# Kernel optimization log

Measured on AMD Instinct MI355X. Metric: run time of the kernel, lower is better.

The kernel has to match this reference:

```python
"""Hybrid bidirectional encoder trunk (1 layer) applied to two request groups with shared weights.

Per layer: RMSNorm -> one combined input projection whose columns are partitioned into
  [MLA q-latent | MLA kv-latent | MLA shared rotary key | dilated-attention q,k,v (3 groups) |
   memory cross-attention q | 3 branch gates]
three parallel token-mixer branches (multi-head latent attention, LongNet dilated sliding-window
attention with T5 relative bias, cross-attention into 256 memory tokens), each projected to D_MODEL,
merged by per-channel sigmoid gates, one output projection, residual add; then RMSNorm -> squared-ReLU
MLP -> residual add.  Final RMSNorm.

Inputs:  x_prompt (BATCH, SEQ, D_MODEL), x_sample (DEC_BATCH, DEC_SEQ, D_MODEL),
         mem_prompt (BATCH, 256, D_MODEL), mem_sample (DEC_BATCH, 256, D_MODEL), weights.
Outputs: (y_prompt (BATCH, SEQ, D_MODEL), y_sample (DEC_BATCH, DEC_SEQ, D_MODEL)).
"""
import jax, jax.numpy as jnp
from jax import lax
import numpy as np

D_MODEL = 2048
BATCH = 2
SEQ = 8192
DEPTH = 1
DEC_BATCH = 8
DEC_SEQ = 4096

N_MEM = 256
MLA_HEADS = 12
Q_LORA = 512
KV_LORA = 512
QK_NOPE = 128
QK_ROPE = 64
V_HEAD = 128
ROPE_THETA = 10000.0
DIL_PAIRS = ((128, 1), (512, 4), (2048, 16))
DIL_GROUPS = 3
DIL_HEADS_PER_GROUP = 4
DIL_HEADS = DIL_GROUPS * DIL_HEADS_PER_GROUP
DIL_HEAD_DIM = 128
X_HEADS = 4
X_HEAD_DIM = 256
NUM_BUCKETS = 32
MAX_DISTANCE = 1024
D_FF = 4 * D_MODEL
N_BRANCH = 3
Q_BLOCK = 128
EPS = 1e-6
NEG_INF = -1e30

SPLIT_SIZES = (Q_LORA, KV_LORA, QK_ROPE, 3 * DIL_HEADS * DIL_HEAD_DIM, X_HEADS * X_HEAD_DIM, N_BRANCH * D_MODEL)
D_IN = Q_LORA + KV_LORA + QK_ROPE + 3 * DIL_HEADS * DIL_HEAD_DIM + X_HEADS * X_HEAD_DIM + N_BRANCH * D_MODEL


def rms_norm(x, g):
    x32 = x.astype(jnp.float32)
    y = x32 * lax.rsqrt(jnp.mean(x32 * x32, axis=-1, keepdims=True) + EPS)
    return (y * g.astype(jnp.float32)).astype(x.dtype)


def apply_rope(x, pos):
    half = QK_ROPE // 2
    inv = 1.0 / (ROPE_THETA ** (jnp.arange(half, dtype=jnp.float32) / half))
    ang = pos.astype(jnp.float32)[:, None] * inv[None, :]
    cos = jnp.cos(ang)[:, None, :]
    sin = jnp.sin(ang)[:, None, :]
    x32 = x.astype(jnp.float32)
    x1, x2 = x32[..., :half], x32[..., half:]
    return jnp.concatenate([x1 * cos - x2 * sin, x2 * cos + x1 * sin], axis=-1).astype(x.dtype)


def t5_bucket(rel):
    nb = NUM_BUCKETS // 2
    ret = (rel > 0).astype(np.int32) * nb
    n = np.abs(rel)
    max_exact = nb // 2
    large = max_exact + (np.log(np.maximum(n, 1) / max_exact) / np.log(MAX_DISTANCE / max_exact)
                         * (nb - max_exact)).astype(np.int32)
    large = np.minimum(large, nb - 1)
    return (ret + np.where(n < max_exact, n, large)).astype(np.int32)


def mla_attention(c_q, c_kv, k_rope, pos, g_qn, w_uq, g_kvn, w_ukv):
    B, S, _ = c_q.shape
    q = (rms_norm(c_q, g_qn) @ w_uq).reshape(B, S, MLA_HEADS, QK_NOPE + QK_ROPE)
    q = jnp.concatenate([q[..., :QK_NOPE], apply_rope(q[..., QK_NOPE:], pos)], axis=-1)
    kv = (rms_norm(c_kv, g_kvn) @ w_ukv).reshape(B, S, MLA_HEADS, QK_NOPE + V_HEAD)
    k_nope, v = kv[..., :QK_NOPE], kv[..., QK_NOPE:]
    k_pe = jnp.broadcast_to(apply_rope(k_rope[:, :, None, :], pos), (B, S, MLA_HEADS, QK_ROPE))
    k = jnp.concatenate([k_nope, k_pe], axis=-1)
    scale = (QK_NOPE + QK_ROPE) ** -0.5

    def block(q0):
        qb = lax.dynamic_slice_in_dim(q, q0, Q_BLOCK, axis=1)
        logits = jnp.einsum('bqhd,bkhd->bhqk', qb, k).astype(jnp.float32) * scale
        p = jax.nn.softmax(logits, axis=-1)
        return jnp.einsum('bhqk,bkhd->bqhd', p.astype(v.dtype), v)

    out = lax.map(block, jnp.arange(S // Q_BLOCK) * Q_BLOCK)
    return out.transpose(1, 0, 2, 3, 4).reshape(B, S, MLA_HEADS * V_HEAD)


def dilated_attention(q, k, v, rel_bias):
    B, S = q.shape[0], q.shape[1]
    scale = DIL_HEAD_DIM ** -0.5
    groups = []
    for g, (w, r) in enumerate(DIL_PAIRS):
        n_side = (w // 2) // r
        offs = np.arange(-n_side, n_side + 1, dtype=np.int32) * r
        pad = n_side * r
        kp = jnp.pad(k[:, :, g], ((0, 0), (pad, pad), (0, 0), (0, 0)))
        vp = jnp.pad(v[:, :, g], ((0, 0), (pad, pad), (0, 0), (0, 0)))
        bias = rel_bias[t5_bucket(offs)][:, g * DIL_HEADS_PER_GROUP:(g + 1) * DIL_HEADS_PER_GROUP].T
        groups.append((offs, pad, q[:, :, g], kp, vp, bias.astype(jnp.float32)))

    def block(q0):
        i = q0 + jnp.arange(Q_BLOCK)
        outs, lses = [], []
        for offs, pad, qg, kp, vp, bias in groups:
            kpos = i[:, None] + offs[None, :]
            kb = jnp.take(kp, kpos + pad, axis=1)
            vb = jnp.take(vp, kpos + pad, axis=1)
            qb = lax.dynamic_slice_in_dim(qg, q0, Q_BLOCK, axis=1)
            logits = jnp.einsum('bqhd,bqkhd->bhqk', qb, kb).astype(jnp.float32) * scale
            logits = logits + bias[None, :, None, :]
            valid = (kpos >= 0) & (kpos < S)
            logits = jnp.where(valid[None, None], logits, NEG_INF)
            m = jnp.max(logits, axis=-1, keepdims=True)
            p = jnp.exp(logits - m)
            s = jnp.sum(p, axis=-1, keepdims=True)
            outs.append(jnp.einsum('bhqk,bqkhd->bqhd', (p / s).astype(vb.dtype), vb))
            lses.append((m + jnp.log(s))[..., 0])
        alpha = jax.nn.softmax(jnp.stack(lses, axis=-1), axis=-1).transpose(0, 2, 1, 3)
        out = sum(alpha[..., gi, None].astype(outs[gi].dtype) * outs[gi] for gi in range(DIL_GROUPS))
        return out

    out = lax.map(block, jnp.arange(S // Q_BLOCK) * Q_BLOCK)
    return out.transpose(1, 0, 2, 3, 4).reshape(B, S, DIL_HEADS_PER_GROUP * DIL_HEAD_DIM)


def memory_cross_attention(q, mem_n, w_mkv):
    B, S = q.shape[0], q.shape[1]
    kv = (mem_n @ w_mkv).reshape(B, mem_n.shape[1], 2, X_HEADS, X_HEAD_DIM)
    k, v = kv[:, :, 0], kv[:, :, 1]
    logits = jnp.einsum('bshd,bmhd->bhsm', q, k).astype(jnp.float32) * (X_HEAD_DIM ** -0.5)
    p = jax.nn.softmax(logits, axis=-1)
    out = jnp.einsum('bhsm,bmhd->bshd', p.astype(v.dtype), v)
    return out.reshape(B, S, X_HEADS * X_HEAD_DIM)


def encoder_layer(x, mem, pos, rel_bias, g_attn, w_in, g_qn, w_uq, g_kvn, w_ukv, g_mem, w_mkv,
                  w_b_mla, w_b_dil, w_b_mem, w_out, g_mlp, w_up, w_down):
    B, S, _ = x.shape
    h = rms_norm(x, g_attn)
    proj = h @ w_in
    cuts = np.cumsum(SPLIT_SIZES)[:-1].tolist()
    c_q, c_kv, k_rope, dil_qkv, x_q, gate_logits = jnp.split(proj, cuts, axis=-1)

    o_mla = mla_attention(c_q, c_kv, k_rope, pos, g_qn, w_uq, g_kvn, w_ukv)
    dil = dil_qkv.reshape(B, S, 3, DIL_GROUPS, DIL_HEADS_PER_GROUP, DIL_HEAD_DIM)
    o_dil = dilated_attention(dil[:, :, 0], dil[:, :, 1], dil[:, :, 2], rel_bias)
    o_mem = memory_cross_attention(x_q.reshape(B, S, X_HEADS, X_HEAD_DIM), rms_norm(mem, g_mem), w_mkv)

    gates = jax.nn.sigmoid(gate_logits.astype(jnp.float32)).astype(x.dtype).reshape(B, S, N_BRANCH, D_MODEL)
    merged = (gates[:, :, 0] * (o_mla @ w_b_mla)
              + gates[:, :, 1] * (o_dil @ w_b_dil)
              + gates[:, :, 2] * (o_mem @ w_b_mem))
    x = x + merged @ w_out
    h = rms_norm(x, g_mlp)
    x = x + jnp.square(jax.nn.relu(h @ w_up)) @ w_down
    return x


def encoder_trunk(x, mem, rel_bias, g_attn, w_in, g_qn, w_uq, g_kvn, w_ukv, g_mem, w_mkv,
                  w_b_mla, w_b_dil, w_b_mem, w_out, g_mlp, w_up, w_down, g_final):
    pos = jnp.arange(x.shape[1])
    for l in range(DEPTH):
        x = encoder_layer(x, mem, pos, rel_bias, g_attn[l], w_in[l], g_qn[l], w_uq[l], g_kvn[l], w_ukv[l],
                          g_mem[l], w_mkv[l], w_b_mla[l], w_b_dil[l], w_b_mem[l], w_out[l],
                          g_mlp[l], w_up[l], w_down[l])
    return rms_norm(x, g_final)


def setup_inputs(seed: int = 0) -> dict:
    key = jax.random.key(seed)
    ks = jax.random.split(key, 32)
    f32 = jnp.float32

    def w(k, fan_in, shape):
        return jax.random.normal(k, shape, f32) * (fan_in ** -0.5)

    def gain(k, shape):
        return 1.0 + 0.02 * jax.random.normal(k, shape, f32)

    L = DEPTH
    return {
        "x_prompt": jax.random.normal(ks[0], (BATCH, SEQ, D_MODEL), f32),
        "x_sample": jax.random.normal(ks[1], (DEC_BATCH, DEC_SEQ, D_MODEL), f32),
        "mem_prompt": jax.random.normal(ks[2], (BATCH, N_MEM, D_MODEL), f32),
        "mem_sample": jax.random.normal(ks[3], (DEC_BATCH, N_MEM, D_MODEL), f32),
        "rel_bias": 0.5 * jax.random.normal(ks[4], (NUM_BUCKETS, DIL_HEADS), f32),
        "g_attn": gain(ks[5], (L, D_MODEL)),
        "w_in": w(ks[6], D_MODEL, (L, D_MODEL, D_IN)),
        "g_q_norm": gain(ks[7], (L, Q_LORA)),
        "w_uq": w(ks[8], Q_LORA, (L, Q_LORA, MLA_HEADS * (QK_NOPE + QK_ROPE))),
        "g_kv_norm": gain(ks[9], (L, KV_LORA)),
        "w_ukv": w(ks[10], KV_LORA, (L, KV_LORA, MLA_HEADS * (QK_NOPE + V_HEAD))),
        "g_mem": gain(ks[11], (L, D_MODEL)),
        "w_mem_kv": w(ks[12], D_MODEL, (L, D_MODEL, 2 * X_HEADS * X_HEAD_DIM)),
        "w_b_mla": w(ks[13], MLA_HEADS * V_HEAD, (L, MLA_HEADS * V_HEAD, D_MODEL)),
        "w_b_dil": w(ks[14], DIL_HEADS_PER_GROUP * DIL_HEAD_DIM, (L, DIL_HEADS_PER_GROUP * DIL_HEAD_DIM, D_MODEL)),
        "w_b_mem": w(ks[15], X_HEADS * X_HEAD_DIM, (L, X_HEADS * X_HEAD_DIM, D_MODEL)),
        "w_out": w(ks[16], D_MODEL, (L, D_MODEL, D_MODEL)),
        "g_mlp": gain(ks[17], (L, D_MODEL)),
        "w_up": w(ks[18], D_MODEL, (L, D_MODEL, D_FF)),
        "w_down": w(ks[19], D_FF, (L, D_FF, D_MODEL)),
        "g_final": gain(ks[20], (D_MODEL,)),
    }


def reference(x_prompt, x_sample, mem_prompt, mem_sample, rel_bias, g_attn, w_in, g_q_norm, w_uq,
              g_kv_norm, w_ukv, g_mem, w_mem_kv, w_b_mla, w_b_dil, w_b_mem, w_out, g_mlp, w_up, w_down,
              g_final):
    y_prompt = encoder_trunk(x_prompt, mem_prompt, rel_bias, g_attn, w_in, g_q_norm, w_uq, g_kv_norm, w_ukv,
                             g_mem, w_mem_kv, w_b_mla, w_b_dil, w_b_mem, w_out, g_mlp, w_up, w_down, g_final)
    y_sample = encoder_trunk(x_sample, mem_sample, rel_bias, g_attn, w_in, g_q_norm, w_uq, g_kv_norm, w_ukv,
                             g_mem, w_mem_kv, w_b_mla, w_b_dil, w_b_mem, w_out, g_mlp, w_up, w_down, g_final)
    return (y_prompt, y_sample)
```

## Files before the change

kernel.hip:

```cpp
#include <hip/hip_runtime.h>
#include <hip/hip_cooperative_groups.h>
#include <cstdio>
#include <cstdint>
#include <cmath>
namespace cg = cooperative_groups;
#ifndef PH
#define PH 0xffff
#endif

#define LAS __attribute__((address_space(3)))
typedef unsigned short bf16_t;
typedef short bf16x8 __attribute__((ext_vector_type(8)));
typedef short s16x4 __attribute__((ext_vector_type(4)));
typedef float f32x4 __attribute__((ext_vector_type(4)));
typedef float f32x2 __attribute__((ext_vector_type(2)));
typedef float f32x16 __attribute__((ext_vector_type(16)));
typedef unsigned u32x4 __attribute__((ext_vector_type(4)));
typedef unsigned u32x2 __attribute__((ext_vector_type(2)));

constexpr int DM = 2048, MC = 8192, NCHUNK = 6, DFF = 8192;
constexpr int NPROJ = 13056;
constexpr int OFF_CQ = 0, OFF_CKV = 512, OFF_KR = 1024, OFF_DIL = 1280, OFF_XQ = 5888, OFF_GATE = 6912;
constexpr int NQ = 2304, NKV = 3072;
constexpr int NMEMROWS = 2560;
constexpr float EPS = 1e-6f;

constexpr size_t WS_CTL  = 0;
constexpr size_t WS_ROPE = 4096;
constexpr size_t WS_BIAS = WS_ROPE + (size_t)8192 * 32 * 8;
constexpr size_t WS_WIN  = WS_BIAS + 8192;
constexpr size_t WS_WUQ  = WS_WIN  + (size_t)NPROJ * 2048 * 2;
constexpr size_t WS_WUKV = WS_WUQ  + (size_t)NQ * 512 * 2;
constexpr size_t WS_WMKV = WS_WUKV + (size_t)NKV * 512 * 2;
constexpr size_t WS_WBM  = WS_WMKV + (size_t)2048 * 2048 * 2;
constexpr size_t WS_WBD  = WS_WBM  + (size_t)2048 * 1536 * 2;
constexpr size_t WS_WBX  = WS_WBD  + (size_t)2048 * 512 * 2;
constexpr size_t WS_WOUT = WS_WBX  + (size_t)2048 * 1024 * 2;
constexpr size_t WS_WUP  = WS_WOUT + (size_t)2048 * 2048 * 2;
constexpr size_t WS_WDN  = WS_WUP  + (size_t)8192 * 2048 * 2;
constexpr size_t WS_MEMN = WS_WDN  + (size_t)2048 * 8192 * 2;
constexpr size_t WS_MEMKV= WS_MEMN + (size_t)NMEMROWS * 2048 * 2;
constexpr size_t WS_H    = WS_MEMKV+ (size_t)NMEMROWS * 2048 * 2;
constexpr size_t WS_PROJ = WS_H    + (size_t)MC * 2048 * 2;
constexpr size_t WS_CQ   = WS_PROJ + (size_t)MC * NPROJ * 2;
constexpr size_t WS_CKV  = WS_CQ   + (size_t)MC * 512 * 2;
constexpr size_t WS_KPE  = WS_CKV  + (size_t)MC * 512 * 2;
constexpr size_t WS_Q    = WS_KPE  + (size_t)MC * 64 * 2;
constexpr size_t WS_KV   = WS_Q    + (size_t)MC * NQ * 2;
constexpr size_t WS_OMLA = WS_KV   + (size_t)MC * NKV * 2;
constexpr size_t WS_ODG  = WS_OMLA + (size_t)MC * 1536 * 2;
constexpr size_t WS_LSE  = WS_ODG  + (size_t)3 * MC * 512 * 4;
constexpr size_t WS_ODIL = WS_LSE  + (size_t)3 * MC * 4 * 4;
constexpr size_t WS_OMEM = WS_ODIL + (size_t)MC * 512 * 2;
constexpr size_t WS_TMP  = WS_OMEM + (size_t)MC * 1024 * 2;
constexpr size_t WS_MERG = WS_TMP  + (size_t)MC * 2048 * 4;
constexpr size_t WS_END  = WS_MERG + (size_t)MC * 2048 * 2;

constexpr int LDS_BYTES = 131072 + 1024;
constexpr int LDS_BIAS_OFF = 126976;

struct Params {
    const float* in[21]; float* out; unsigned char* ws;
    float inv[32];
    unsigned char bkt[3][132];
    int pad;
};

namespace pg8 {
constexpr int BM = 256, BK = 64, HALF = 128, HTB = HALF * BK * 2, STAGE_BYTES = 8 * HTB, NXCD = 8, WGM = 8;
__host__ __device__ __forceinline__ int lds_byte(int r, int c) { const int st = (r >> 4) * 2 + (c >> 5), rr = r & 15, cc = c & 31, ob = rr * 64 + cc * 2; return st * 1024 + (ob ^ (((ob >> 9) & 1) << 5)); }
__host__ __device__ __forceinline__ void stage_rc(int b, int& R, int& C) { const int st = b / 1024, sb = b % 1024, swz = sb ^ (((sb >> 9) & 1) << 5); R = (st >> 1) * 16 + swz / 64; C = (st & 1) * 32 + (swz % 64) / 2; }
__host__ __device__ __forceinline__ int perm32(int rho) { const int n = rho >> 4, i = rho & 15; return 8 * (i >> 2) + 4 * n + (i & 3); }
struct Unit { int pm, pn; };
struct Gemm { const bf16_t* A; const bf16_t* Bt; int M, N, K; };
struct StaticOrder {
    int nM, nN, nwg, G, c;
    __host__ __device__ void init(int M, int N, int G_, int c_) { nM = M / BM; nN = N / BM; nwg = nM * nN; G = G_; c = c_; }
    __host__ __device__ bool next(int i, Unit& u) const {
        const long L = (long)i * G + c; if (L >= nwg) return false;
        int wgid = (int)L; { const int q = nwg / NXCD, r = nwg % NXCD, xcd = wgid % NXCD, off = wgid / NXCD; wgid = (xcd < r ? xcd * (q + 1) : r * (q + 1) + (xcd - r) * q) + off; }
        const int nig = WGM * nN, gid = wgid / nig, fm = gid * WGM, gsz = (nM - fm) < WGM ? (nM - fm) : WGM;
        u.pm = fm + ((wgid % nig) % gsz); u.pn = (wgid % nig) / gsz; return true;
    }
};
__device__ __forceinline__ unsigned cvt_pk_bf16(float lo, float hi) { unsigned r; asm volatile("v_cvt_pk_bf16_f32 %0, %1, %2" : "=v"(r) : "v"(lo), "v"(hi)); return r; }
__device__ __forceinline__ u32x4 pack8(f32x4 v0, f32x4 v1) { u32x4 w; w.x = cvt_pk_bf16(v0[0], v0[1]); w.y = cvt_pk_bf16(v0[2], v0[3]); w.z = cvt_pk_bf16(v1[0], v1[1]); w.w = cvt_pk_bf16(v1[2], v1[3]); return w; }
__device__ __forceinline__ float bf2f(unsigned short h) { return __uint_as_float(((unsigned)h) << 16); }

template <int ACT  > struct EpiStore {
    static constexpr bool PERM = true;
    bf16_t* O; int ldc;
    __device__ __forceinline__ void operator()(const f32x4 (&acc)[2][2][4][2], const Unit& u, int wr, int wc, int fr, int fq) const {
        const int row0 = u.pm * BM + wr * 64 + fr, col0 = u.pn * BM + wc * 32 + 8 * fq;
#pragma unroll
        for (int ai = 0; ai < 2; ++ai)
#pragma unroll
            for (int m = 0; m < 4; ++m) { bf16_t* rowp = O + (size_t)(row0 + ai * HALF + m * 16) * ldc + col0;
#pragma unroll
                for (int bj = 0; bj < 2; ++bj) { f32x4 v0 = acc[ai][bj][m][0], v1 = acc[ai][bj][m][1];
                    if (ACT == 1) {
#pragma unroll
                        for (int e = 0; e < 4; ++e) { float a = fmaxf(v0[e], 0.f), b = fmaxf(v1[e], 0.f); v0[e] = a * a; v1[e] = b * b; } }
                    *(u32x4*)(rowp + bj * HALF) = pack8(v0, v1); } }
    }
};
struct EpiQRope {
    static constexpr bool PERM = true;
    bf16_t* Q; const f32x2* rope; int posmask;
    __device__ __forceinline__ void operator()(const f32x4 (&acc)[2][2][4][2], const Unit& u, int wr, int wc, int fr, int fq) const {
        const int row0 = u.pm * BM + wr * 64 + fr, col0 = u.pn * BM + wc * 32 + 8 * fq;
#pragma unroll
        for (int ai = 0; ai < 2; ++ai)
#pragma unroll
            for (int m = 0; m < 4; ++m) { const int row = row0 + ai * HALF + m * 16; const int pos = row & posmask;
#pragma unroll
                for (int bj = 0; bj < 2; ++bj) { const int c = col0 + bj * HALF; f32x4 v0 = acc[ai][bj][m][0], v1 = acc[ai][bj][m][1];
                    if (u.pn < 6) { const int h = c >> 7, d = c & 127; *(u32x4*)(Q + (size_t)row * NQ + h * 192 + d) = pack8(v0, v1); }
                    else { const int cc = c - 1536, h = cc >> 6, p = cc & 63, j = p >> 3; f32x4 o1, o2;
                        const f32x2* rp = rope + (size_t)pos * 32 + 4 * j;
#pragma unroll
                        for (int e = 0; e < 4; ++e) { const f32x2 cs = rp[e]; o1[e] = v0[e] * cs.x - v1[e] * cs.y; o2[e] = v1[e] * cs.x + v0[e] * cs.y; }
                        *(u32x4*)(Q + (size_t)row * NQ + h * 192 + 128 + p) = pack8(o1, o2); } } }
    }
};
template <int MODE  > struct EpiGate {
    static constexpr bool PERM = true;
    const bf16_t* gate; float* tmp; bf16_t* merged;
    __device__ __forceinline__ void operator()(const f32x4 (&acc)[2][2][4][2], const Unit& u, int wr, int wc, int fr, int fq) const {
        const int row0 = u.pm * BM + wr * 64 + fr, col0 = u.pn * BM + wc * 32 + 8 * fq;
#pragma unroll
        for (int ai = 0; ai < 2; ++ai)
#pragma unroll
            for (int m = 0; m < 4; ++m) { const int row = row0 + ai * HALF + m * 16;
#pragma unroll
                for (int bj = 0; bj < 2; ++bj) { const int c = col0 + bj * HALF;
                    const u32x4 gw = *(const u32x4*)(gate + (size_t)row * NPROJ + c);
                    f32x4 v0 = acc[ai][bj][m][0], v1 = acc[ai][bj][m][1];
#pragma unroll
                    for (int e = 0; e < 4; ++e) {
                        const unsigned w0 = gw[e >> 1], w1 = gw[2 + (e >> 1)];
                        const float g0 = __uint_as_float((e & 1) ? (w0 & 0xffff0000u) : (w0 << 16)), g1 = __uint_as_float((e & 1) ? (w1 & 0xffff0000u) : (w1 << 16));
                        v0[e] *= 1.f / (1.f + __expf(-g0)); v1[e] *= 1.f / (1.f + __expf(-g1)); }
                    float* tp = tmp + (size_t)row * DM + c;
                    if (MODE == 0) { *(f32x4*)tp = v0; *(f32x4*)(tp + 4) = v1; }
                    else { const f32x4 t0 = *(const f32x4*)tp, t1 = *(const f32x4*)(tp + 4); v0 += t0; v1 += t1;
                        if (MODE == 1) { *(f32x4*)tp = v0; *(f32x4*)(tp + 4) = v1; }
                        else *(u32x4*)(merged + (size_t)row * DM + c) = pack8(v0, v1); } } }
    }
};
struct EpiResid {
    static constexpr bool PERM = true;
    const float* base; float* out;
    __device__ __forceinline__ void operator()(const f32x4 (&acc)[2][2][4][2], const Unit& u, int wr, int wc, int fr, int fq) const {
        const int row0 = u.pm * BM + wr * 64 + fr, col0 = u.pn * BM + wc * 32 + 8 * fq;
#pragma unroll
        for (int ai = 0; ai < 2; ++ai)
#pragma unroll
            for (int m = 0; m < 4; ++m) { const size_t off = (size_t)(row0 + ai * HALF + m * 16) * DM + col0;
#pragma unroll
                for (int bj = 0; bj < 2; ++bj) { const f32x4 b0 = *(const f32x4*)(base + off + bj * HALF), b1 = *(const f32x4*)(base + off + bj * HALF + 4);
                    *(f32x4*)(out + off + bj * HALF) = b0 + acc[ai][bj][m][0]; *(f32x4*)(out + off + bj * HALF + 4) = b1 + acc[ai][bj][m][1]; } }
    }
};

template <class Epi>
__device__ __forceinline__ void gemm_phase(LAS unsigned char* lds, const Gemm g, const StaticOrder& S, const Epi& E) {
    int tid_ = threadIdx.x; asm volatile("" : "+v"(tid_));
    const int tid = tid_, wid = __builtin_amdgcn_readfirstlane(tid >> 6), lane = tid & 63, wr = wid >> 2, wc = wid & 3, fr = lane & 15, fq = lane >> 4;
    const int K = g.K, nt = K / BK;
    unsigned voffA[2], voffB[2];
#pragma unroll
    for (int i = 0; i < 2; ++i) { int R, C; stage_rc(tid * 16 + i * 8192, R, C); const int Rb = Epi::PERM ? ((R & ~31) + perm32(R & 31)) : R;
        voffA[i] = (unsigned)(R * K + C) * 2u; voffB[i] = (unsigned)(Rb * K + C) * 2u; }
    const size_t kstep = (size_t)(BK * 2);
    const size_t hstep = (size_t)HALF * K * 2;
    const size_t tstep = 2 * hstep;
    const unsigned ldsw = (unsigned)wid * 1024u;
    const int aoff = lds_byte(wr * 64 + fr, fq * 8), boff = lds_byte(wc * 32 + fr, fq * 8);
#define PG8_SA(b, h) (((b) * 2 + (h)) * HTB)
#define PG8_SB(b, h) ((4 + (b) * 2 + (h)) * HTB)
#define PG8_STAGE(bufoff, gbase, voff) do { _Pragma("unroll") for (int _i = 0; _i < 2; ++_i) \
        __builtin_amdgcn_global_load_lds((const unsigned*)((const char*)(gbase) + (voff)[_i]), (LAS unsigned*)(lds + (bufoff) + ldsw + _i * 8192), 16, 0, 0); } while (0)
#define PG8_LDA(dst, b, h) do { _Pragma("unroll") for (int m = 0; m < 4; ++m) _Pragma("unroll") for (int k = 0; k < 2; ++k) dst[m][k] = *(const LAS bf16x8*)(lds + PG8_SA(b, h) + aoff + m * 2048 + k * 1024); } while (0)
#define PG8_LDB(dst, b, h) do { _Pragma("unroll") for (int n = 0; n < 2; ++n) _Pragma("unroll") for (int k = 0; k < 2; ++k) dst[n][k] = *(const LAS bf16x8*)(lds + PG8_SB(b, h) + boff + n * 2048 + k * 1024); } while (0)
#define PG8_MMA(ai, bj, At, Bt) do { __builtin_amdgcn_s_setprio(1); _Pragma("unroll") for (int m = 0; m < 4; ++m) _Pragma("unroll") for (int n = 0; n < 2; ++n) _Pragma("unroll") for (int k = 0; k < 2; ++k) \
        acc[ai][bj][m][n] = __builtin_amdgcn_mfma_f32_16x16x32_bf16(Bt[n][k], At[m][k], acc[ai][bj][m][n], 0, 0, 0); __builtin_amdgcn_s_setprio(0); } while (0)
#define PG8_WAIT_V(n) asm volatile("s_waitcnt vmcnt(" #n ")" ::: "memory")
#define PG8_WAIT_L(n) asm volatile("s_waitcnt lgkmcnt(" #n ")" ::: "memory")
#define PG8_BAR __builtin_amdgcn_s_barrier()
#define PG8_SCHED __builtin_amdgcn_sched_barrier(0)
    Unit cur, nxt; int ui = 0;
    if (!S.next(0, cur)) return;
    f32x4 acc[2][2][4][2];
#pragma unroll
    for (int a = 0; a < 2; ++a)
#pragma unroll
        for (int b = 0; b < 2; ++b)
#pragma unroll
            for (int m = 0; m < 4; ++m)
#pragma unroll
                for (int n = 0; n < 2; ++n) acc[a][b][m][n] = (f32x4){0.f, 0.f, 0.f, 0.f};
    bf16x8 At[4][2], B0[2][2], B1[2][2];
    const char* cA = (const char*)g.A + (size_t)cur.pm * tstep; const char* cB = (const char*)g.Bt + (size_t)cur.pn * tstep;
    PG8_STAGE(PG8_SB(0, 0), cB, voffB); PG8_STAGE(PG8_SB(0, 1), cB + hstep, voffB); PG8_STAGE(PG8_SA(0, 0), cA, voffA); PG8_STAGE(PG8_SA(0, 1), cA + hstep, voffA);
    if (wr == 1) PG8_BAR;
    PG8_WAIT_V(2); PG8_BAR;
    PG8_STAGE(PG8_SB(1, 0), cB + kstep, voffB); PG8_STAGE(PG8_SA(1, 0), cA + kstep, voffA); PG8_STAGE(PG8_SB(1, 1), cB + hstep + kstep, voffB);
    PG8_WAIT_V(6); PG8_BAR;
    for (;;) {
        const bool has_next = S.next(ui + 1, nxt);
        const char* nA = has_next ? (const char*)g.A + (size_t)nxt.pm * tstep : cA; const char* nB = has_next ? (const char*)g.Bt + (size_t)nxt.pn * tstep : cB;
        for (int t = 0; t < nt; t += 2) {
            const bool last = (t == nt - 2);
            const char* a1 = cA + (size_t)(t + 1) * kstep;
            const char* a2 = last ? nA : cA + (size_t)(t + 2) * kstep; const char* b2 = last ? nB : cB + (size_t)(t + 2) * kstep;
            const char* a3 = a2 + kstep; const char* b3 = b2 + kstep;
            PG8_LDB(B0, 0, 0); PG8_LDB(B1, 0, 1); PG8_SCHED; PG8_LDA(At, 0, 0); PG8_STAGE(PG8_SA(1, 1), a1 + hstep, voffA);
            PG8_WAIT_V(8); PG8_WAIT_L(0); PG8_BAR; PG8_MMA(0, 0, At, B0); PG8_MMA(0, 1, At, B1); PG8_BAR; PG8_SCHED;
            PG8_LDA(At, 0, 1); PG8_STAGE(PG8_SB(0, 0), b2, voffB); PG8_STAGE(PG8_SB(0, 1), b2 + hstep, voffB); PG8_STAGE(PG8_SA(0, 0), a2, voffA);
            PG8_WAIT_V(8); PG8_WAIT_L(0); PG8_BAR; PG8_MMA(1, 0, At, B0); PG8_MMA(1, 1, At, B1); PG8_BAR; PG8_SCHED;
            PG8_LDB(B0, 1, 0); PG8_LDB(B1, 1, 1); PG8_SCHED; PG8_LDA(At, 1, 0); PG8_STAGE(PG8_SA(0, 1), a2 + hstep, voffA);
            PG8_WAIT_V(8); PG8_WAIT_L(0); PG8_BAR; PG8_MMA(0, 0, At, B0); PG8_MMA(0, 1, At, B1); PG8_BAR; PG8_SCHED;
            PG8_LDA(At, 1, 1); PG8_STAGE(PG8_SB(1, 0), b3, voffB); PG8_STAGE(PG8_SB(1, 1), b3 + hstep, voffB); PG8_STAGE(PG8_SA(1, 0), a3, voffA);
            PG8_WAIT_V(8); PG8_WAIT_L(0); PG8_BAR; PG8_MMA(1, 0, At, B0); PG8_MMA(1, 1, At, B1); PG8_BAR; PG8_SCHED;
        }
        if (wr == 0) PG8_BAR;
        E(acc, cur, wr, wc, fr, fq);
        if (!has_next) break;
#pragma unroll
        for (int a = 0; a < 2; ++a)
#pragma unroll
            for (int b = 0; b < 2; ++b)
#pragma unroll
                for (int m = 0; m < 4; ++m)
#pragma unroll
                    for (int n = 0; n < 2; ++n) acc[a][b][m][n] = (f32x4){0.f, 0.f, 0.f, 0.f};
        cur = nxt; cA = nA; cB = nB; ++ui;
        if (wr == 1) PG8_BAR;
    }
    PG8_WAIT_V(0);
    PG8_BAR;
#undef PG8_SA
#undef PG8_SB
#undef PG8_STAGE
#undef PG8_LDA
#undef PG8_LDB
#undef PG8_MMA
#undef PG8_WAIT_V
#undef PG8_WAIT_L
#undef PG8_BAR
#undef PG8_SCHED
}
}

namespace att {
#define KSWZ(row, colB) ((row) * 256 + ((colB) ^ (((row) & 7) << 4)))
#define XSWZ(row, colB) ((row) * 128 + ((colB) ^ ((((row) >> 1) & 7) << 4)))
#define SBAR() __builtin_amdgcn_sched_barrier(0)
__device__ __forceinline__ int crow(int r, int hi) { return (r & 3) + 8 * (r >> 2) + 4 * hi; }
__device__ __forceinline__ unsigned cvtpk(float lo, float hi) { unsigned r; asm volatile("v_cvt_pk_bf16_f32 %0, %1, %2" : "=v"(r) : "v"(lo), "v"(hi)); return r; }
__device__ __forceinline__ bf16x8 ld8(const bf16_t* p) { return *reinterpret_cast<const bf16x8*>(p); }

__device__ __forceinline__ void partialSM(f32x16& p0, f32x16& p1, float& m_reg, float& mn, float& alpha, const float C, const float thr) {
    float pmax = p0[0];
#pragma unroll
    for (int r = 1; r < 16; ++r) pmax = fmaxf(pmax, p0[r]);
#pragma unroll
    for (int r = 0; r < 16; ++r) pmax = fmaxf(pmax, p1[r]);
    { auto rr = __builtin_amdgcn_permlane32_swap(__float_as_uint(pmax), __float_as_uint(pmax), false, false);
      pmax = fmaxf(__uint_as_float(rr[0]), __uint_as_float(rr[1])); }
    if (__builtin_expect(__all(pmax - m_reg <= thr), 1)) { mn = m_reg; alpha = 1.f; }
    else { mn = fmaxf(m_reg, pmax); alpha = __builtin_amdgcn_exp2f((m_reg - mn) * C); m_reg = mn; }
    const float mnC = -mn * C;
#pragma unroll
    for (int r = 0; r < 16; ++r) p0[r] = fmaf(p0[r], C, mnC);
#pragma unroll
    for (int r = 0; r < 16; ++r) p1[r] = fmaf(p1[r], C, mnC);
#pragma unroll
    for (int r = 0; r < 16; ++r) p0[r] = __builtin_amdgcn_exp2f(p0[r]);
}
__device__ __forceinline__ void finishSM(f32x16& p0, f32x16& p1, float alpha, float& l_reg, bf16x8& pa0, bf16x8& pa1, bf16x8& pa2, bf16x8& pa3) {
#pragma unroll
    for (int r = 0; r < 16; ++r) p1[r] = __builtin_amdgcn_exp2f(p1[r]);
    float ps = 0;
#pragma unroll
    for (int r = 0; r < 16; ++r) ps += p0[r];
#pragma unroll
    for (int r = 0; r < 16; ++r) ps += p1[r];
    { auto rr = __builtin_amdgcn_permlane32_swap(__float_as_uint(ps), __float_as_uint(ps), false, false);
      ps = __uint_as_float(rr[0]) + __uint_as_float(rr[1]); }
    l_reg = l_reg * alpha + ps;
#define PK4(P, BASE, OUT) do { unsigned a0 = cvtpk(P[BASE + 0], P[BASE + 1]), a1 = cvtpk(P[BASE + 2], P[BASE + 3]);   \
    unsigned b0 = cvtpk(P[BASE + 4], P[BASE + 5]), b1 = cvtpk(P[BASE + 6], P[BASE + 7]);                              \
    auto r0 = __builtin_amdgcn_permlane32_swap(a0, b0, false, false); auto r1 = __builtin_amdgcn_permlane32_swap(a1, b1, false, false); \
    u32x4 w = {r0[0], r1[0], r0[1], r1[1]}; OUT = *reinterpret_cast<bf16x8*>(&w); } while (0)
    PK4(p0, 0, pa0); PK4(p0, 8, pa1); PK4(p1, 0, pa2); PK4(p1, 8, pa3);
#undef PK4
}
__device__ __forceinline__ int v_st(int k, int c) { const int kk = (k & ~0xC) | ((k & 4) << 1) | ((k & 8) >> 1); return ((kk >> 3) * 4 + (c >> 5)) * 512 + ((kk & 7) * 32 + (c & 31)) * 2; }
__device__ __forceinline__ int v_rd_base(int lane) { return ((lane & 3) << 3) | (((lane >> 2) & 3) << 6) | (((lane >> 4) & 1) << 5) | (((lane >> 5) & 1) << 8); }
constexpr int v_rd_off(int d0, int ks, int half) { return d0 * 512 + ks * 4096 + half * 2048; }
template <int OFF> __device__ __forceinline__ s16x4 tr_read(int vb) {
    s16x4 r; asm volatile("ds_read_b64_tr_b16 %0, %1 offset:%2" : "=&v"(r) : "v"(vb), "i"(OFF) : "memory"); return r;
}
template <int D0> __device__ __forceinline__ void pv_one(f32x16& od, int vb, bf16x8 pa0, bf16x8 pa1, bf16x8 pa2, bf16x8 pa3) {
    const s16x4 l0 = tr_read<v_rd_off(D0, 0, 0)>(vb), h0 = tr_read<v_rd_off(D0, 0, 1)>(vb), l1 = tr_read<v_rd_off(D0, 1, 0)>(vb), h1 = tr_read<v_rd_off(D0, 1, 1)>(vb);
    const s16x4 l2 = tr_read<v_rd_off(D0, 2, 0)>(vb), h2 = tr_read<v_rd_off(D0, 2, 1)>(vb), l3 = tr_read<v_rd_off(D0, 3, 0)>(vb), h3 = tr_read<v_rd_off(D0, 3, 1)>(vb);
    asm volatile("s_waitcnt lgkmcnt(0)" ::: "memory"); SBAR();
#define PK(L, H) (bf16x8){L[0], L[1], L[2], L[3], H[0], H[1], H[2], H[3]}
    od = __builtin_amdgcn_mfma_f32_32x32x16_bf16(pa0, PK(l0, h0), od, 0, 0, 0);
    od = __builtin_amdgcn_mfma_f32_32x32x16_bf16(pa1, PK(l1, h1), od, 0, 0, 0);
    od = __builtin_amdgcn_mfma_f32_32x32x16_bf16(pa2, PK(l2, h2), od, 0, 0, 0);
    od = __builtin_amdgcn_mfma_f32_32x32x16_bf16(pa3, PK(l3, h3), od, 0, 0, 0);
#undef PK
}
__device__ __forceinline__ void pv_d0(f32x16* o, int vb, bf16x8 pa0, bf16x8 pa1, bf16x8 pa2, bf16x8 pa3) {
    pv_one<0>(o[0], vb, pa0, pa1, pa2, pa3); pv_one<1>(o[1], vb, pa0, pa1, pa2, pa3); pv_one<2>(o[2], vb, pa0, pa1, pa2, pa3); pv_one<3>(o[3], vb, pa0, pa1, pa2, pa3);
}

template <int RX, bool HOLDX, bool DIL>
__device__ __forceinline__ void attn_unit(const bf16_t* __restrict__ Qb, long ldq,
                                          const bf16_t* __restrict__ Kh, const bf16_t* __restrict__ Vh, long ldk,
                                          const bf16_t* __restrict__ Kx, long ldkx,
                                          const int NT, const float SCALE,
                                          bf16_t* Ob, long ldo, float* Of, long ldof, float* Lse, long ldl,
                                          const int q0, const int ssub, const float* biasL, char* lds) {
    constexpr int NX = RX / 16, NQH = 8 + (HOLDX ? NX : 0);
    constexpr int SHM_V = 64 * 128 * 2, SHM_K = 64 * 128 * 2, SHM_X = 64 * (RX ? RX : 8) * 2;
    int tid_ = threadIdx.x; asm volatile("" : "+v"(tid_));
    const int tid = tid_, wid = tid >> 6, lane = tid & 63, r32 = lane & 31, hi = lane >> 5;
    char* V_lds = lds; char* K_lds = lds + 2 * SHM_V; char* X_lds = lds + 2 * SHM_V + 2 * SHM_K;
    float* ws = (float*)(lds + 2 * SHM_V + 2 * SHM_K + 2 * SHM_X) + wid * 64; float* li_l = ws; float* al_l = ws + 32;
    const float C = SCALE * 1.4426950408889634f, thr = 8.f / SCALE;
    float m_reg = DIL ? -1e29f : -1e30f, l_reg = 0; f32x16 o[4] = {}; bf16x8 qr[NQH];
    const bf16_t* Qw = Qb + (long)(wid * 32 + r32) * ldq + hi * 8;
#pragma unroll
    for (int d0 = 0; d0 < NQH; ++d0) qr[d0] = ld8(Qw + d0 * 16);
    const int sr = tid >> 4, sc = (tid & 15) * 8, vst0 = v_st(sr, sc), vst1 = v_st(32 + sr, sc);
    const int xr = tid >> 3, xc = (tid & 7) * 8;
    const int vb0 = (int)(uintptr_t)V_lds + v_rd_base(lane);
    const int kbase = DIL ? q0 - 64 : 0;
    bf16x8 vs0, vs1, ks0, ks1, xs0, xs1;
#define ROWK(k) (DIL ? (long)min(max((k), 0), ssub - 1) : (long)(k))
#define SLOAD(k0) do { const long ra_ = ROWK(kbase + (k0) + sr), rb_ = ROWK(kbase + (k0) + 32 + sr); \
        vs0 = ld8(Vh + ra_ * ldk + sc); vs1 = ld8(Vh + rb_ * ldk + sc); ks0 = ld8(Kh + ra_ * ldk + sc); ks1 = ld8(Kh + rb_ * ldk + sc); \
        if constexpr (RX == 64) { xs0 = ld8(Kx + (long)((k0) + xr) * ldkx + xc); } \
        if constexpr (RX == 128) { xs0 = ld8(Kx + ra_ * ldkx + sc); xs1 = ld8(Kx + rb_ * ldkx + sc); } } while (0)
#define SWRITE(b) do { *(bf16x8*)(V_lds + (b) * SHM_V + vst0) = vs0; *(bf16x8*)(V_lds + (b) * SHM_V + vst1) = vs1; const int kc = sc * 2; \
        *(bf16x8*)(K_lds + (b) * SHM_K + KSWZ(sr, kc)) = ks0; *(bf16x8*)(K_lds + (b) * SHM_K + KSWZ(32 + sr, kc)) = ks1; \
        if constexpr (RX == 64) { *(bf16x8*)(X_lds + (b) * SHM_X + XSWZ(xr, xc * 2)) = xs0; } \
        if constexpr (RX == 128) { *(bf16x8*)(X_lds + (b) * SHM_X + KSWZ(sr, kc)) = xs0; *(bf16x8*)(X_lds + (b) * SHM_X + KSWZ(32 + sr, kc)) = xs1; } } while (0)
#define SWAIT() asm volatile("s_waitcnt vmcnt(0)" ::: "memory")
#define RESC(a) do { if (__any((a) < 1.f)) { if (hi == 0) al_l[r32] = (a); asm volatile("s_waitcnt lgkmcnt(0)" ::: "memory"); \
        _Pragma("unroll") for (int d = 0; d < 4; ++d) _Pragma("unroll") for (int r = 0; r < 16; ++r) o[d][r] *= al_l[crow(r, hi)]; } } while (0)
#define QKT(P0, P1, b) do { P0 = f32x16{}; P1 = f32x16{}; const char* Kb_ = K_lds + (b) * SHM_K; const char* Xb_ = X_lds + (b) * SHM_X; \
        _Pragma("unroll") for (int d0 = 0; d0 < 8; ++d0) { const int cb = (d0 * 16 + hi * 8) * 2; \
            const bf16x8 b0 = *reinterpret_cast<const bf16x8*>(Kb_ + KSWZ(r32, cb)); const bf16x8 b1 = *reinterpret_cast<const bf16x8*>(Kb_ + KSWZ(32 + r32, cb)); \
            P0 = __builtin_amdgcn_mfma_f32_32x32x16_bf16(b0, qr[d0], P0, 0, 0, 0); P1 = __builtin_amdgcn_mfma_f32_32x32x16_bf16(b1, qr[d0], P1, 0, 0, 0); } \
        _Pragma("unroll") for (int x = 0; x < NX; ++x) { const int cb = (x * 16 + hi * 8) * 2; bf16x8 b0, b1; \
            if constexpr (RX == 64) { b0 = *reinterpret_cast<const bf16x8*>(Xb_ + XSWZ(r32, cb)); b1 = *reinterpret_cast<const bf16x8*>(Xb_ + XSWZ(32 + r32, cb)); } \
            else { b0 = *reinterpret_cast<const bf16x8*>(Xb_ + KSWZ(r32, cb)); b1 = *reinterpret_cast<const bf16x8*>(Xb_ + KSWZ(32 + r32, cb)); } \
            bf16x8 qx; if constexpr (HOLDX) qx = qr[(8 + x) < NQH ? (8 + x) : 0]; else qx = ld8(Qw + (8 + x) * 16); \
            P0 = __builtin_amdgcn_mfma_f32_32x32x16_bf16(b0, qx, P0, 0, 0, 0); P1 = __builtin_amdgcn_mfma_f32_32x32x16_bf16(b1, qx, P1, 0, 0, 0); } } while (0)
#define MASK(P0, P1, t) do { if constexpr (DIL) { const int qq_ = q0 + wid * 32 + r32; const int kt_ = q0 - 64 + (t) * 64 + 4 * hi; \
        _Pragma("unroll") for (int r = 0; r < 16; ++r) { const int kk_ = kt_ + (r & 3) + 8 * (r >> 2); const int rel_ = kk_ - qq_; \
            { const bool ok_ = (rel_ >= -64) & (rel_ <= 64) & (kk_ >= 0) & (kk_ < ssub); const float b_ = biasL[min(max(rel_ + 64, 0), 128)]; P0[r] = ok_ ? P0[r] + b_ : -1e30f; } \
            { const int k2_ = kk_ + 32, r2_ = rel_ + 32; const bool ok_ = (r2_ >= -64) & (r2_ <= 64) & (k2_ >= 0) & (k2_ < ssub); const float b_ = biasL[min(max(r2_ + 64, 0), 128)]; P1[r] = ok_ ? P1[r] + b_ : -1e30f; } } } } while (0)
    f32x16 pA0, pA1, pB0, pB1; float mnA, mnB, alA, alB; bf16x8 pa0, pa1, pa2, pa3;
    SLOAD(0); SWAIT(); SWRITE(0); __syncthreads();
    QKT(pA0, pA1, 0); MASK(pA0, pA1, 0); partialSM(pA0, pA1, m_reg, mnA, alA, C, thr);
    SLOAD(64);
    SWAIT(); SWRITE(1); __syncthreads();
    for (int j = 1; j + 1 < NT; j += 2) {
        SBAR(); QKT(pB0, pB1, 1); MASK(pB0, pB1, j);
        finishSM(pA0, pA1, alA, l_reg, pa0, pa1, pa2, pa3); SBAR();
        SLOAD((j + 1) * 64); SBAR();
        pv_d0(o, vb0, pa0, pa1, pa2, pa3); partialSM(pB0, pB1, m_reg, mnB, alB, C, thr);
        __syncthreads(); SWAIT(); SWRITE(0);
        RESC(alB); __syncthreads();
        SBAR(); QKT(pA0, pA1, 0); MASK(pA0, pA1, j + 1);
        finishSM(pB0, pB1, alB, l_reg, pa0, pa1, pa2, pa3); SBAR();
        SLOAD((j + 2) * 64); SBAR();
        pv_d0(o, vb0 + SHM_V, pa0, pa1, pa2, pa3); partialSM(pA0, pA1, m_reg, mnA, alA, C, thr);
        __syncthreads(); SWAIT(); SWRITE(1);
        RESC(alA); __syncthreads();
    }
    SBAR(); QKT(pB0, pB1, 1); MASK(pB0, pB1, NT - 1);
    finishSM(pA0, pA1, alA, l_reg, pa0, pa1, pa2, pa3); SBAR();
    pv_d0(o, vb0, pa0, pa1, pa2, pa3); partialSM(pB0, pB1, m_reg, mnB, alB, C, thr);
    __syncthreads(); RESC(alB);
    finishSM(pB0, pB1, alB, l_reg, pa0, pa1, pa2, pa3); SBAR();
    pv_d0(o, vb0 + SHM_V, pa0, pa1, pa2, pa3);
    if (hi == 0) li_l[r32] = l_reg; asm volatile("s_waitcnt lgkmcnt(0)" ::: "memory");
    float rli[16];
#pragma unroll
    for (int r = 0; r < 16; ++r) rli[r] = __builtin_amdgcn_rcpf(li_l[crow(r, hi)]);
    if constexpr (DIL) {
        float* Ow = Of + (long)(wid * 32) * ldof;
#pragma unroll
        for (int r = 0; r < 16; ++r) { const int orow = crow(r, hi);
#pragma unroll
            for (int d0 = 0; d0 < 4; ++d0) Ow[(long)orow * ldof + d0 * 32 + r32] = o[d0][r] * rli[r]; }
        if (hi == 0) Lse[(long)(wid * 32 + r32) * ldl] = m_reg * SCALE + __logf(l_reg);
    } else {
        bf16_t* Ow = Ob + (long)(wid * 32) * ldo;
#pragma unroll
        for (int r = 0; r < 16; ++r) { const int orow = crow(r, hi);
#pragma unroll
            for (int d0 = 0; d0 < 4; ++d0) Ow[(long)orow * ldo + d0 * 32 + r32] = (bf16_t)(cvtpk(o[d0][r] * rli[r], 0.f) & 0xffffu); }
    }
    __syncthreads();
#undef ROWK
#undef SLOAD
#undef SWRITE
#undef SWAIT
#undef RESC
#undef QKT
#undef MASK
}
}

__device__ __forceinline__ float wave_sum(float v) {
#pragma unroll
    for (int o = 1; o < 64; o <<= 1) v += __shfl_xor(v, o);
    return v;
}
__device__ __forceinline__ unsigned f2bf(float f) { unsigned u = __float_as_uint(f); return (u + 0x7fffu + ((u >> 16) & 1u)) >> 16; }
__device__ __forceinline__ unsigned pk2(float lo, float hi) { return f2bf(lo) | (f2bf(hi) << 16); }
__device__ __forceinline__ float bfbits2f(unsigned h) { return __uint_as_float(h << 16); }

__device__ __forceinline__ int src_col(int mat, int n) {
    if (mat == 0) return n < 1088 ? n : (n < 1280 ? -1 : n - 192);
    if (mat == 1) { if (n < 1536) { return (n >> 7) * 192 + (n & 127); }
        const int cc = n - 1536, h = cc >> 6, p = cc & 63, j = p >> 3, e = p & 7; const int orig = (e < 4) ? (4 * j + e) : (32 + 4 * j + (e - 4)); return h * 192 + 128 + orig; }
    return n;
}
__device__ __forceinline__ void transpose_item(const float* W, int K, int Nsrc, int Ndst, bf16_t* WT, int mat, LAS float* scr, int item, int lane) {
    const int nblk = Ndst / 32, kb = item / nblk, nb = item % nblk, k0 = 64 * kb, n0 = 32 * nb;
    const int sc = src_col(mat, n0 + (lane & 31));
#pragma unroll 8
    for (int i = 0; i < 32; ++i) { const int kk = 2 * i + (lane >> 5); scr[kk * 33 + (lane & 31)] = (sc >= 0) ? W[(size_t)(k0 + kk) * Nsrc + sc] : 0.f; }
    asm volatile("s_waitcnt lgkmcnt(0)" ::: "memory");
    const int c = lane & 7;
#pragma unroll
    for (int j = 0; j < 4; ++j) { const int n = (lane >> 3) + 8 * j; const LAS float* s = scr + (8 * c) * 33 + n;
        u32x4 o; o.x = pk2(s[0 * 33], s[1 * 33]); o.y = pk2(s[2 * 33], s[3 * 33]); o.z = pk2(s[4 * 33], s[5 * 33]); o.w = pk2(s[6 * 33], s[7 * 33]);
        *(u32x4*)(WT + (size_t)(n0 + n) * K + k0 + 8 * c) = o; }
    asm volatile("s_waitcnt lgkmcnt(0)" ::: "memory");
}
__device__ __forceinline__ void norm_row_bf16(const float* xrow, const float* g, bf16_t* orow, int lane) {
    const f32x4* xr = (const f32x4*)xrow + lane; f32x4 v[8]; float s = 0.f;
#pragma unroll
    for (int j = 0; j < 8; ++j) { v[j] = xr[64 * j]; s += (v[j].x * v[j].x + v[j].y * v[j].y) + (v[j].z * v[j].z + v[j].w * v[j].w); }
    const float rstd = rsqrtf(wave_sum(s) * (1.f / 2048.f) + EPS);
    const f32x4* gr = (const f32x4*)g + lane; u32x2* o8 = (u32x2*)orow + lane;
#pragma unroll
    for (int j = 0; j < 8; ++j) { const f32x4 gg = gr[64 * j]; u32x2 w; w.x = pk2(v[j].x * rstd * gg.x, v[j].y * rstd * gg.y); w.y = pk2(v[j].z * rstd * gg.z, v[j].w * rstd * gg.w); o8[64 * j] = w; }
}
__device__ __forceinline__ void norm_row_f32(float* xrow, const float* g, int lane) {
    f32x4* xr = (f32x4*)xrow + lane; f32x4 v[8]; float s = 0.f;
#pragma unroll
    for (int j = 0; j < 8; ++j) { v[j] = xr[64 * j]; s += (v[j].x * v[j].x + v[j].y * v[j].y) + (v[j].z * v[j].z + v[j].w * v[j].w); }
    const float rstd = rsqrtf(wave_sum(s) * (1.f / 2048.f) + EPS);
    const f32x4* gr = (const f32x4*)g + lane;
#pragma unroll
    for (int j = 0; j < 8; ++j) { const f32x4 gg = gr[64 * j]; xr[64 * j] = v[j] * rstd * gg; }
}

__global__ void __launch_bounds__(512, 2) fwd_megakernel(Params P) {
    extern __shared__ __attribute__((aligned(16))) unsigned char lds[];
    cg::grid_group grid = cg::this_grid();
    const int G = gridDim.x, bx = blockIdx.x, NGW = G * 8;
#define OPQ() int tid_ = threadIdx.x; asm volatile("" : "+v"(tid_)); const int tid = tid_, lane = tid & 63, wave = __builtin_amdgcn_readfirstlane(tid >> 6), gw = bx * 8 + wave; (void)tid; (void)lane; (void)gw; WSP()
    LAS unsigned char* ldsl = (LAS unsigned char*)lds;
#define WSP() unsigned char* ws = P.ws; asm volatile("" : "+s"(ws))
#define ROPE ((const f32x2*)(ws + WS_ROPE))
#define BIAS ((float*)(ws + WS_BIAS))
#define WIN ((bf16_t*)(ws + WS_WIN))
#define WUQ ((bf16_t*)(ws + WS_WUQ))
#define WUKV ((bf16_t*)(ws + WS_WUKV))
#define WMKV ((bf16_t*)(ws + WS_WMKV))
#define WBM ((bf16_t*)(ws + WS_WBM))
#define WBD ((bf16_t*)(ws + WS_WBD))
#define WBX ((bf16_t*)(ws + WS_WBX))
#define WOUT ((bf16_t*)(ws + WS_WOUT))
#define WUP ((bf16_t*)(ws + WS_WUP))
#define WDN ((bf16_t*)(ws + WS_WDN))
#define MEMN ((bf16_t*)(ws + WS_MEMN))
#define MEMKV ((bf16_t*)(ws + WS_MEMKV))
#define H ((bf16_t*)(ws + WS_H))
#define PROJ ((bf16_t*)(ws + WS_PROJ))
#define UPACT ((bf16_t*)(ws + WS_PROJ))
#define CQ ((bf16_t*)(ws + WS_CQ))
#define CKV ((bf16_t*)(ws + WS_CKV))
#define KPE ((bf16_t*)(ws + WS_KPE))
#define QB ((bf16_t*)(ws + WS_Q))
#define KVB ((bf16_t*)(ws + WS_KV))
#define OMLA ((bf16_t*)(ws + WS_OMLA))
#define ODG ((float*)(ws + WS_ODG))
#define LSEB ((float*)(ws + WS_LSE))
#define ODIL ((bf16_t*)(ws + WS_ODIL))
#define OMEM ((bf16_t*)(ws + WS_OMEM))
#define TMP ((float*)(ws + WS_TMP))
#define MERG ((bf16_t*)(ws + WS_MERG))

    {
        OPQ();
        LAS float* scr = (LAS float*)(ldsl + wave * 16384);
        constexpr int I0 = 32 * (NPROJ / 32), I1 = 8 * (NQ / 32), I2 = 8 * (NKV / 32), I3 = 32 * 64, I4 = 24 * 64, I5 = 8 * 64, I6 = 16 * 64, I7 = 32 * 64, I8 = 32 * 256, I9 = 128 * 64;
        constexpr int NITEMS = I0 + I1 + I2 + I3 + I4 + I5 + I6 + I7 + I8 + I9;
        for (int it = gw; it < NITEMS; it += NGW) {
            int r = it;
            if (r < I0) { transpose_item(P.in[6], 2048, 12864, NPROJ, WIN, 0, scr, r, lane); continue; } r -= I0;
            if (r < I1) { transpose_item(P.in[8], 512, NQ, NQ, WUQ, 1, scr, r, lane); continue; } r -= I1;
            if (r < I2) { transpose_item(P.in[10], 512, NKV, NKV, WUKV, 2, scr, r, lane); continue; } r -= I2;
            if (r < I3) { transpose_item(P.in[12], 2048, 2048, 2048, WMKV, 2, scr, r, lane); continue; } r -= I3;
            if (r < I4) { transpose_item(P.in[13], 1536, 2048, 2048, WBM, 2, scr, r, lane); continue; } r -= I4;
            if (r < I5) { transpose_item(P.in[14], 512, 2048, 2048, WBD, 2, scr, r, lane); continue; } r -= I5;
            if (r < I6) { transpose_item(P.in[15], 1024, 2048, 2048, WBX, 2, scr, r, lane); continue; } r -= I6;
            if (r < I7) { transpose_item(P.in[16], 2048, 2048, 2048, WOUT, 2, scr, r, lane); continue; } r -= I7;
            if (r < I8) { transpose_item(P.in[18], 2048, 8192, 8192, WUP, 2, scr, r, lane); continue; } r -= I8;
            transpose_item(P.in[19], 8192, 2048, 2048, WDN, 2, scr, r, lane);
        }
        for (int idx = bx * 512 + tid; idx < 8192 * 32; idx += G * 512) {
            const int pos = idx >> 5, i = idx & 31; const float ang = (float)pos * P.inv[i];
            float t = ang * 0.15915494309189535f; t = t - floorf(t);
            const float rr = (t > 0.5f ? t - 1.f : t) * 6.283185307179586f;
            ((f32x2*)(ws + WS_ROPE))[idx] = (f32x2){__cosf(rr), __sinf(rr)};
        }
        for (int idx = bx * 512 + tid; idx < 12 * 129; idx += G * 512) {
            const int gh = idx / 129, k = idx % 129, g = gh >> 2;
            BIAS[idx] = P.in[4][(int)P.bkt[g][k] * 12 + gh] * 11.313708498984761f;
        }
        for (int m = gw; m < NMEMROWS; m += NGW) {
            const float* src = (m < 512) ? P.in[2] + (size_t)m * DM : P.in[3] + (size_t)(m - 512) * DM;
            norm_row_bf16(src, P.in[11], MEMN + (size_t)m * DM, lane);
        }
    }
    grid.sync();

    for (int ch = 0; ch < NCHUNK; ++ch) {
        const float* xin = (ch < 2) ? P.in[0] + (size_t)ch * MC * DM : P.in[1] + (size_t)(ch - 2) * MC * DM;
        float* xout = P.out + (size_t)ch * MC * DM;
        const int S = (ch < 2) ? 8192 : 4096;
        { OPQ(); for (int m = gw; m < MC; m += NGW) norm_row_bf16(xin + (size_t)m * DM, P.in[5], H + (size_t)m * DM, lane); }
        grid.sync();
        if ((PH & 8) && ch == 0) { WSP(); pg8::Gemm g{MEMN, WMKV, NMEMROWS, 2048, 2048}; pg8::StaticOrder So; So.init(NMEMROWS, 2048, G, G - 1 - bx);
            pg8::EpiStore<0> E{MEMKV, 2048}; pg8::gemm_phase(ldsl, g, So, E); }
        if (PH & 8) { WSP(); pg8::Gemm g{H, WIN, MC, NPROJ, 2048}; pg8::StaticOrder So; So.init(MC, NPROJ, G, bx);
          pg8::EpiStore<0> E{PROJ, NPROJ}; pg8::gemm_phase(ldsl, g, So, E); }
        grid.sync();
        { OPQ();
        for (int m = gw; m < MC; m += NGW) {
            const bf16_t* pr = PROJ + (size_t)m * NPROJ;
            {   const u32x4 w = *((const u32x4*)(pr + OFF_CQ) + lane); float v[8]; float s = 0.f;
#pragma unroll
                for (int e = 0; e < 4; ++e) { v[2 * e] = __uint_as_float(w[e] << 16); v[2 * e + 1] = __uint_as_float(w[e] & 0xffff0000u); s += v[2 * e] * v[2 * e] + v[2 * e + 1] * v[2 * e + 1]; }
                const float rstd = rsqrtf(wave_sum(s) * (1.f / 512.f) + EPS); const f32x4* gp = (const f32x4*)(P.in[7]) + 2 * lane; const f32x4 g0 = gp[0], g1 = gp[1];
                u32x4 o; o.x = pk2(v[0] * rstd * g0.x, v[1] * rstd * g0.y); o.y = pk2(v[2] * rstd * g0.z, v[3] * rstd * g0.w); o.z = pk2(v[4] * rstd * g1.x, v[5] * rstd * g1.y); o.w = pk2(v[6] * rstd * g1.z, v[7] * rstd * g1.w);
                *((u32x4*)(CQ + (size_t)m * 512) + lane) = o; }
            {   const u32x4 w = *((const u32x4*)(pr + OFF_CKV) + lane); float v[8]; float s = 0.f;
#pragma unroll
                for (int e = 0; e < 4; ++e) { v[2 * e] = __uint_as_float(w[e] << 16); v[2 * e + 1] = __uint_as_float(w[e] & 0xffff0000u); s += v[2 * e] * v[2 * e] + v[2 * e + 1] * v[2 * e + 1]; }
                const float rstd = rsqrtf(wave_sum(s) * (1.f / 512.f) + EPS); const f32x4* gp = (const f32x4*)(P.in[9]) + 2 * lane; const f32x4 g0 = gp[0], g1 = gp[1];
                u32x4 o; o.x = pk2(v[0] * rstd * g0.x, v[1] * rstd * g0.y); o.y = pk2(v[2] * rstd * g0.z, v[3] * rstd * g0.w); o.z = pk2(v[4] * rstd * g1.x, v[5] * rstd * g1.y); o.w = pk2(v[6] * rstd * g1.z, v[7] * rstd * g1.w);
                *((u32x4*)(CKV + (size_t)m * 512) + lane) = o; }
            if (lane < 32) { const float x1 = bfbits2f(pr[OFF_KR + lane]), x2 = bfbits2f(pr[OFF_KR + 32 + lane]); const int pos = m & (S - 1);
                const f32x2 cs = ROPE[(size_t)pos * 32 + lane]; const int j = lane >> 2, e = lane & 3;
                KPE[(size_t)m * 64 + 8 * j + e] = (bf16_t)f2bf(x1 * cs.x - x2 * cs.y); KPE[(size_t)m * 64 + 8 * j + 4 + e] = (bf16_t)f2bf(x2 * cs.x + x1 * cs.y); }
        } }
        grid.sync();
        if (PH & 16) { WSP(); pg8::Gemm g{CQ, WUQ, MC, NQ, 512}; pg8::StaticOrder So; So.init(MC, NQ, G, bx);
          pg8::EpiQRope E{QB, ROPE, S - 1}; pg8::gemm_phase(ldsl, g, So, E); }
        if (PH & 32) { WSP(); pg8::Gemm g{CKV, WUKV, MC, NKV, 512}; pg8::StaticOrder So; So.init(MC, NKV, G, (bx + 128) % G);
          pg8::EpiStore<0> E{KVB, NKV}; pg8::gemm_phase(ldsl, g, So, E); }
        grid.sync();
        for (int u = bx; u < 1024; u += G) {
            OPQ();
            if ((PH & 1) && u < 384) {
                const int h = u >> 5, qb = u & 31, rowq = qb * 256, seqbase = (rowq / S) * S;
                att::attn_unit<64, true, false>(QB + (size_t)rowq * NQ + h * 192, NQ, KVB + (size_t)seqbase * NKV + h * 256, KVB + (size_t)seqbase * NKV + h * 256 + 128, NKV,
                    KPE + (size_t)seqbase * 64, 64, S / 64, 0.07216878364870322f, OMLA + (size_t)rowq * 1536 + h * 128, 1536, nullptr, 0, nullptr, 0, 0, 0, nullptr, (char*)lds);
            } else if ((PH & 2) && u >= 384 && u < 768) {
                const int v = u - 384, g = v >> 7, w = v & 127, hh = w >> 5, x = w & 31;
                const int per = S / 256, sq = x / per, y = x % per, r = (g == 0) ? 1 : (g == 1 ? 4 : 16), nblk = per / r, c = y / nblk, qb = y % nblk;
                const int seqbase = sq * S, ssub = S / r, q0 = qb * 256;
                float* bl = (float*)(lds + LDS_BIAS_OFF);
                if (tid < 129) bl[tid] = BIAS[(g * 4 + hh) * 129 + tid];
                __syncthreads();
                const size_t tok0 = (size_t)seqbase + c;
                const bf16_t* kb = PROJ + tok0 * NPROJ + OFF_DIL + 1536 + g * 512 + hh * 128;
                att::attn_unit<0, false, true>(PROJ + (tok0 + (size_t)r * q0) * NPROJ + OFF_DIL + g * 512 + hh * 128, (long)r * NPROJ, kb, kb + 1536, (long)r * NPROJ,
                    nullptr, 0, 6, 0.08838834764831845f, nullptr, 0, ODG + ((size_t)g * MC + tok0 + (size_t)r * q0) * 512 + hh * 128, (long)r * 512,
                    LSEB + ((size_t)g * MC + tok0 + (size_t)r * q0) * 4 + hh, (long)r * 4, q0, ssub, bl, (char*)lds);
            } else if ((PH & 4) && u >= 768) {
                const int v = u - 768, vh = v & 1, w = v >> 1, h = w >> 5, qb = w & 31, rowq = qb * 256;
                const int bg = (ch < 2) ? ch : 2 + (ch - 2) * 2 + rowq / 4096;
                const bf16_t* kb = MEMKV + (size_t)bg * 256 * 2048 + h * 256;
                att::attn_unit<128, false, false>(PROJ + (size_t)rowq * NPROJ + OFF_XQ + h * 256, NPROJ, kb, kb + 1024 + vh * 128, 2048, kb + 128, 2048, 4, 0.0625f,
                    OMEM + (size_t)rowq * 1024 + h * 256 + vh * 128, 1024, nullptr, 0, nullptr, 0, 0, 0, nullptr, (char*)lds);
            }
        }
        grid.sync();
        { OPQ();
        for (int m = gw; m < MC; m += NGW) {
            const int hh = lane >> 4; float l[3], wgt[3];
#pragma unroll
            for (int g = 0; g < 3; ++g) l[g] = LSEB[((size_t)g * MC + m) * 4 + hh];
            const float mx = fmaxf(l[0], fmaxf(l[1], l[2])); float sum = 0.f;
#pragma unroll
            for (int g = 0; g < 3; ++g) { wgt[g] = __expf(l[g] - mx); sum += wgt[g]; }
            const float inv = 1.f / sum; f32x4 a0 = {0.f, 0.f, 0.f, 0.f}, a1 = {0.f, 0.f, 0.f, 0.f};
#pragma unroll
            for (int g = 0; g < 3; ++g) { const f32x4* op = (const f32x4*)(ODG + ((size_t)g * MC + m) * 512) + 2 * lane; a0 += op[0] * (wgt[g] * inv); a1 += op[1] * (wgt[g] * inv); }
            u32x4 o; o.x = pk2(a0.x, a0.y); o.y = pk2(a0.z, a0.w); o.z = pk2(a1.x, a1.y); o.w = pk2(a1.z, a1.w);
            *((u32x4*)(ODIL + (size_t)m * 512) + lane) = o;
        } }
        if (PH & 64) { WSP(); pg8::Gemm g{OMLA, WBM, MC, 2048, 1536}; pg8::StaticOrder So; So.init(MC, 2048, G, bx);
          pg8::EpiGate<0> E{PROJ + OFF_GATE, TMP, MERG}; pg8::gemm_phase(ldsl, g, So, E); }
        grid.sync();
        if (PH & 128) { WSP(); pg8::Gemm g{ODIL, WBD, MC, 2048, 512}; pg8::StaticOrder So; So.init(MC, 2048, G, bx);
          pg8::EpiGate<1> E{PROJ + OFF_GATE + 2048, TMP, MERG}; pg8::gemm_phase(ldsl, g, So, E); }
        if (PH & 256) { WSP(); pg8::Gemm g{OMEM, WBX, MC, 2048, 1024}; pg8::StaticOrder So; So.init(MC, 2048, G, bx);
          pg8::EpiGate<2> E{PROJ + OFF_GATE + 4096, TMP, MERG}; pg8::gemm_phase(ldsl, g, So, E); }
        grid.sync();
        if (PH & 512) { WSP(); pg8::Gemm g{MERG, WOUT, MC, 2048, 2048}; pg8::StaticOrder So; So.init(MC, 2048, G, bx);
          pg8::EpiResid E{xin, xout}; pg8::gemm_phase(ldsl, g, So, E); }
        grid.sync();
        { OPQ(); for (int m = gw; m < MC; m += NGW) norm_row_bf16(xout + (size_t)m * DM, P.in[17], H + (size_t)m * DM, lane); }
        grid.sync();
        if (PH & 1024) { WSP(); pg8::Gemm g{H, WUP, MC, DFF, 2048}; pg8::StaticOrder So; So.init(MC, DFF, G, bx);
          pg8::EpiStore<1> E{UPACT, DFF}; pg8::gemm_phase(ldsl, g, So, E); }
        grid.sync();
        if (PH & 2048) { WSP(); pg8::Gemm g{UPACT, WDN, MC, 2048, DFF}; pg8::StaticOrder So; So.init(MC, 2048, G, bx);
          pg8::EpiResid E{xout, xout}; pg8::gemm_phase(ldsl, g, So, E); }
        grid.sync();
        { OPQ(); for (int m = gw; m < MC; m += NGW) norm_row_f32(xout + (size_t)m * DM, P.in[20], lane); }
    }
}

static int t5_bucket_host(int rel) {
    const int nb = 16; int ret = (rel > 0) ? nb : 0; const int n = rel < 0 ? -rel : rel; const int max_exact = nb / 2;
    int large = max_exact + (int)(std::log((double)(n > 1 ? n : 1) / max_exact) / std::log(1024.0 / max_exact) * (nb - max_exact));
    if (large > nb - 1) large = nb - 1;
    return ret + (n < max_exact ? n : large);
}
extern "C" void kernel_launch(void* const* d_in, const int* in_sizes, int n_in, void* d_out, int out_size, void* d_ws, size_t ws_size, hipStream_t stream) {
    static int grid = 0;
    if (grid == 0) {
        if (n_in != 21 || ws_size < WS_END) { fprintf(stderr, "kernel_launch: n_in %d ws %zu (need %zu)\n", n_in, ws_size, (size_t)WS_END); grid = -1; return; }
        int dev = 0, cus = 0, per_cu = 0;
        hipGetDevice(&dev); hipDeviceGetAttribute(&cus, hipDeviceAttributeMultiprocessorCount, dev);
        hipFuncSetAttribute((const void*)fwd_megakernel, hipFuncAttributeMaxDynamicSharedMemorySize, LDS_BYTES);
        hipOccupancyMaxActiveBlocksPerMultiprocessor(&per_cu, (const void*)fwd_megakernel, 512, LDS_BYTES);
        if (per_cu < 1) per_cu = 1;
        grid = cus * 1;
        (void)hipGetLastError();
    }
    if (grid < 0) return;
    Params p{};
    for (int i = 0; i < 21; ++i) p.in[i] = (const float*)d_in[i];
    p.out = (float*)d_out; p.ws = (unsigned char*)d_ws;
    for (int i = 0; i < 32; ++i) p.inv[i] = 1.0f / powf(10000.0f, (float)i / 32.0f);
    const int dil[3] = {1, 4, 16};
    for (int g = 0; g < 3; ++g) for (int k = 0; k < 129; ++k) p.bkt[g][k] = (unsigned char)t5_bucket_host((k - 64) * dil[g]);
    void* args[] = {&p};
    hipError_t e = hipLaunchCooperativeKernel((const void*)fwd_megakernel, dim3(grid), dim3(512), args, LDS_BYTES, stream);
    if (e != hipSuccess) fprintf(stderr, "cooperative launch failed: %s (grid %d)\n", hipGetErrorString(e), grid);
}
```

Baseline: 11.86 ms.

## Fuse RMSNorms into GEMM epilogues and split-K MLA attention heads

Moves the latent and MLP RMSNorm scaling into GEMM epilogues. Producer epilogues accumulate per-row sums of squares with atomics, and the consumer GEMM multiplies its output by the rsqrt factor, since the row scale commutes with the matmul. The post-attention norm pass and its grid sync are removed, and the shared rotary key is roped directly in the projection epilogue. MLA attention for heads 8-11 is split into two key halves whose partial outputs are merged by log-sum-exp, to balance attention work across units. The cost is extra atomics, extra workspace and a changed unit schedule.

```diff
diff --git a/kernel.hip b/kernel.hip
--- a/kernel.hip
+++ b/kernel.hip
@@ -9,6 +9,7 @@
 #endif
 
 #define LAS __attribute__((address_space(3)))
+#define GAS __attribute__((address_space(1)))
 typedef unsigned short bf16_t;
 typedef short bf16x8 __attribute__((ext_vector_type(8)));
 typedef short s16x4 __attribute__((ext_vector_type(4)));
@@ -18,6 +19,8 @@
 typedef unsigned u32x4 __attribute__((ext_vector_type(4)));
 typedef unsigned u32x2 __attribute__((ext_vector_type(2)));
 
+__device__ __forceinline__ float shx(float v, int lane, int mask) { return __int_as_float(__builtin_amdgcn_ds_bpermute((lane ^ mask) << 2, __float_as_int(v))); }
+__device__ __forceinline__ int opaque_tid(int wv) { int l; asm volatile("v_mbcnt_lo_u32_b32 %0, -1, 0\n\tv_mbcnt_hi_u32_b32 %0, -1, %0" : "=v"(l)); return wv * 64 + l; }
 constexpr int DM = 2048, MC = 8192, NCHUNK = 6, DFF = 8192;
 constexpr int NPROJ = 13056;
 constexpr int OFF_CQ = 0, OFF_CKV = 512, OFF_KR = 1024, OFF_DIL = 1280, OFF_XQ = 5888, OFF_GATE = 6912;
@@ -54,7 +57,11 @@
 constexpr size_t WS_OMEM = WS_ODIL + (size_t)MC * 512 * 2;
 constexpr size_t WS_TMP  = WS_OMEM + (size_t)MC * 1024 * 2;
 constexpr size_t WS_MERG = WS_TMP  + (size_t)MC * 2048 * 4;
-constexpr size_t WS_END  = WS_MERG + (size_t)MC * 2048 * 2;
+constexpr size_t WS_SSQ  = WS_MERG + (size_t)MC * 2048 * 2;
+constexpr size_t WS_SSQ2 = WS_SSQ  + (size_t)MC * 2 * 4;
+constexpr size_t WS_MLP  = WS_SSQ2 + (size_t)MC * 4;
+constexpr size_t WS_MLSE = WS_MLP  + (size_t)2 * MC * 512 * 4;
+constexpr size_t WS_END  = WS_MLSE + (size_t)2 * MC * 4 * 4;
 
 constexpr int LDS_BYTES = 131072 + 1024;
 constexpr int LDS_BIAS_OFF = 126976;
@@ -72,7 +79,7 @@
 __host__ __device__ __forceinline__ void stage_rc(int b, int& R, int& C) { const int st = b / 1024, sb = b % 1024, swz = sb ^ (((sb >> 9) & 1) << 5); R = (st >> 1) * 16 + swz / 64; C = (st & 1) * 32 + (swz % 64) / 2; }
 __host__ __device__ __forceinline__ int perm32(int rho) { const int n = rho >> 4, i = rho & 15; return 8 * (i >> 2) + 4 * n + (i & 3); }
 struct Unit { int pm, pn; };
-struct Gemm { const bf16_t* A; const bf16_t* Bt; int M, N, K; };
+struct Gemm { const bf16_t* A; const bf16_t* Bt; int M, N, K, lda; };
 struct StaticOrder {
     int nM, nN, nwg, G, c;
     __host__ __device__ void init(int M, int N, int G_, int c_) { nM = M / BM; nN = N / BM; nwg = nM * nN; G = G_; c = c_; }
@@ -87,40 +94,76 @@
 __device__ __forceinline__ u32x4 pack8(f32x4 v0, f32x4 v1) { u32x4 w; w.x = cvt_pk_bf16(v0[0], v0[1]); w.y = cvt_pk_bf16(v0[2], v0[3]); w.z = cvt_pk_bf16(v1[0], v1[1]); w.w = cvt_pk_bf16(v1[2], v1[3]); return w; }
 __device__ __forceinline__ float bf2f(unsigned short h) { return __uint_as_float(((unsigned)h) << 16); }
 
-template <int ACT  > struct EpiStore {
+__device__ __forceinline__ void st16(bf16_t* p, u32x4 v) { *(GAS u32x4*)p = v; }
+__device__ __forceinline__ void stf4(float* p, f32x4 v) { *(GAS f32x4*)p = v; }
+__device__ __forceinline__ f32x4 ldf4(const float* p) { return *(const GAS f32x4*)p; }
+__device__ __forceinline__ float sq8(f32x4 a, f32x4 b) { return (a[0] * a[0] + a[1] * a[1]) + (a[2] * a[2] + a[3] * a[3]) + (b[0] * b[0] + b[1] * b[1]) + (b[2] * b[2] + b[3] * b[3]); }
+template <int ACT  , bool RS> struct EpiStore {
     static constexpr bool PERM = true;
-    bf16_t* O; int ldc;
+    bf16_t* O; int ldc; const float* rs; int rss; float invdim;
     __device__ __forceinline__ void operator()(const f32x4 (&acc)[2][2][4][2], const Unit& u, int wr, int wc, int fr, int fq) const {
         const int row0 = u.pm * BM + wr * 64 + fr, col0 = u.pn * BM + wc * 32 + 8 * fq;
 #pragma unroll
         for (int ai = 0; ai < 2; ++ai)
 #pragma unroll
-            for (int m = 0; m < 4; ++m) { bf16_t* rowp = O + (size_t)(row0 + ai * HALF + m * 16) * ldc + col0;
+            for (int m = 0; m < 4; ++m) { const int row = row0 + ai * HALF + m * 16; bf16_t* rowp = O + (size_t)row * ldc + col0;
+                float sc = 1.f; if (RS) sc = rsqrtf(*(const GAS float*)(rs + (size_t)row * rss) * invdim + EPS);
 #pragma unroll
                 for (int bj = 0; bj < 2; ++bj) { f32x4 v0 = acc[ai][bj][m][0], v1 = acc[ai][bj][m][1];
+                    if (RS) { v0 *= sc; v1 *= sc; }
                     if (ACT == 1) {
 #pragma unroll
                         for (int e = 0; e < 4; ++e) { float a = fmaxf(v0[e], 0.f), b = fmaxf(v1[e], 0.f); v0[e] = a * a; v1[e] = b * b; } }
-                    *(u32x4*)(rowp + bj * HALF) = pack8(v0, v1); } }
+                    st16(rowp + bj * HALF, pack8(v0, v1)); } }
+    }
+};
+struct EpiProj {
+    static constexpr bool PERM = true;
+    bf16_t* O; float* ssq; bf16_t* kpe; const f32x2* rope; int posmask;
+    __device__ __forceinline__ void operator()(const f32x4 (&acc)[2][2][4][2], const Unit& u, int wr, int wc, int fr, int fq) const {
+        const int row0 = u.pm * BM + wr * 64 + fr, col0 = u.pn * BM + wc * 32 + 8 * fq;
+        if (u.pn == 4) {
+            if (wc < 2) {
+                const int p = wc * 32 + 8 * fq, j = p >> 3;
+#pragma unroll
+                for (int ai = 0; ai < 2; ++ai)
+#pragma unroll
+                    for (int m = 0; m < 4; ++m) { const int row = row0 + ai * HALF + m * 16; const int pos = row & posmask;
+                        const f32x4 v0 = acc[ai][0][m][0], v1 = acc[ai][0][m][1]; f32x4 o1, o2; const f32x2* rp = rope + (size_t)pos * 32 + 4 * j;
+#pragma unroll
+                        for (int e = 0; e < 4; ++e) { const f32x2 cs = *(const GAS f32x2*)(rp + e); o1[e] = v0[e] * cs.x - v1[e] * cs.y; o2[e] = v1[e] * cs.x + v0[e] * cs.y; }
+                        st16(kpe + (size_t)row * 64 + p, pack8(o1, o2)); }
+            }
+            return;
+        }
+#pragma unroll
+        for (int ai = 0; ai < 2; ++ai)
+#pragma unroll
+            for (int m = 0; m < 4; ++m) { const int row = row0 + ai * HALF + m * 16; bf16_t* rowp = O + (size_t)row * NPROJ + col0;
+                st16(rowp, pack8(acc[ai][0][m][0], acc[ai][0][m][1])); st16(rowp + HALF, pack8(acc[ai][1][m][0], acc[ai][1][m][1]));
+                if (u.pn < 4) { float s = sq8(acc[ai][0][m][0], acc[ai][0][m][1]) + sq8(acc[ai][1][m][0], acc[ai][1][m][1]);
+                    { const int ln_ = fq * 16 + fr; s += shx(s, ln_, 16); s += shx(s, ln_, 32); }
+                    if (fq == 0) __hip_atomic_fetch_add(ssq + (size_t)row * 2 + (u.pn >> 1), s, __ATOMIC_RELAXED, __HIP_MEMORY_SCOPE_AGENT); } }
     }
 };
 struct EpiQRope {
     static constexpr bool PERM = true;
-    bf16_t* Q; const f32x2* rope; int posmask;
+    bf16_t* Q; const f32x2* rope; int posmask; const float* ssq;
     __device__ __forceinline__ void operator()(const f32x4 (&acc)[2][2][4][2], const Unit& u, int wr, int wc, int fr, int fq) const {
         const int row0 = u.pm * BM + wr * 64 + fr, col0 = u.pn * BM + wc * 32 + 8 * fq;
 #pragma unroll
         for (int ai = 0; ai < 2; ++ai)
 #pragma unroll
             for (int m = 0; m < 4; ++m) { const int row = row0 + ai * HALF + m * 16; const int pos = row & posmask;
-#pragma unroll
-                for (int bj = 0; bj < 2; ++bj) { const int c = col0 + bj * HALF; f32x4 v0 = acc[ai][bj][m][0], v1 = acc[ai][bj][m][1];
-                    if (u.pn < 6) { const int h = c >> 7, d = c & 127; *(u32x4*)(Q + (size_t)row * NQ + h * 192 + d) = pack8(v0, v1); }
+                const float sc = rsqrtf(*(const GAS float*)(ssq + (size_t)row * 2) * (1.f / 512.f) + EPS);
+#pragma unroll
+                for (int bj = 0; bj < 2; ++bj) { const int c = col0 + bj * HALF; const f32x4 v0 = acc[ai][bj][m][0] * sc, v1 = acc[ai][bj][m][1] * sc;
+                    if (u.pn < 6) { const int h = c >> 7, d = c & 127; st16(Q + (size_t)row * NQ + h * 192 + d, pack8(v0, v1)); }
                     else { const int cc = c - 1536, h = cc >> 6, p = cc & 63, j = p >> 3; f32x4 o1, o2;
                         const f32x2* rp = rope + (size_t)pos * 32 + 4 * j;
 #pragma unroll
-                        for (int e = 0; e < 4; ++e) { const f32x2 cs = rp[e]; o1[e] = v0[e] * cs.x - v1[e] * cs.y; o2[e] = v1[e] * cs.x + v0[e] * cs.y; }
-                        *(u32x4*)(Q + (size_t)row * NQ + h * 192 + 128 + p) = pack8(o1, o2); } } }
+                        for (int e = 0; e < 4; ++e) { const f32x2 cs = *(const GAS f32x2*)(rp + e); o1[e] = v0[e] * cs.x - v1[e] * cs.y; o2[e] = v1[e] * cs.x + v0[e] * cs.y; }
+                        st16(Q + (size_t)row * NQ + h * 192 + 128 + p, pack8(o1, o2)); } } }
     }
 };
 template <int MODE  > struct EpiGate {
@@ -134,7 +177,7 @@
             for (int m = 0; m < 4; ++m) { const int row = row0 + ai * HALF + m * 16;
 #pragma unroll
                 for (int bj = 0; bj < 2; ++bj) { const int c = col0 + bj * HALF;
-                    const u32x4 gw = *(const u32x4*)(gate + (size_t)row * NPROJ + c);
+                    const u32x4 gw = *(const GAS u32x4*)(gate + (size_t)row * NPROJ + c);
                     f32x4 v0 = acc[ai][bj][m][0], v1 = acc[ai][bj][m][1];
 #pragma unroll
                     for (int e = 0; e < 4; ++e) {
@@ -142,39 +185,43 @@
                         const float g0 = __uint_as_float((e & 1) ? (w0 & 0xffff0000u) : (w0 << 16)), g1 = __uint_as_float((e & 1) ? (w1 & 0xffff0000u) : (w1 << 16));
                         v0[e] *= 1.f / (1.f + __expf(-g0)); v1[e] *= 1.f / (1.f + __expf(-g1)); }
                     float* tp = tmp + (size_t)row * DM + c;
-                    if (MODE == 0) { *(f32x4*)tp = v0; *(f32x4*)(tp + 4) = v1; }
-                    else { const f32x4 t0 = *(const f32x4*)tp, t1 = *(const f32x4*)(tp + 4); v0 += t0; v1 += t1;
-                        if (MODE == 1) { *(f32x4*)tp = v0; *(f32x4*)(tp + 4) = v1; }
-                        else *(u32x4*)(merged + (size_t)row * DM + c) = pack8(v0, v1); } } }
+                    if (MODE == 0) { stf4(tp, v0); stf4(tp + 4, v1); }
+                    else { v0 += ldf4(tp); v1 += ldf4(tp + 4);
+                        if (MODE == 1) { stf4(tp, v0); stf4(tp + 4, v1); }
+                        else st16(merged + (size_t)row * DM + c, pack8(v0, v1)); } } }
     }
 };
-struct EpiResid {
+template <bool NRM> struct EpiResid {
     static constexpr bool PERM = true;
-    const float* base; float* out;
+    const float* base; float* out; bf16_t* hb; float* ssq2;
     __device__ __forceinline__ void operator()(const f32x4 (&acc)[2][2][4][2], const Unit& u, int wr, int wc, int fr, int fq) const {
         const int row0 = u.pm * BM + wr * 64 + fr, col0 = u.pn * BM + wc * 32 + 8 * fq;
 #pragma unroll
         for (int ai = 0; ai < 2; ++ai)
 #pragma unroll
-            for (int m = 0; m < 4; ++m) { const size_t off = (size_t)(row0 + ai * HALF + m * 16) * DM + col0;
-#pragma unroll
-                for (int bj = 0; bj < 2; ++bj) { const f32x4 b0 = *(const f32x4*)(base + off + bj * HALF), b1 = *(const f32x4*)(base + off + bj * HALF + 4);
-                    *(f32x4*)(out + off + bj * HALF) = b0 + acc[ai][bj][m][0]; *(f32x4*)(out + off + bj * HALF + 4) = b1 + acc[ai][bj][m][1]; } }
+            for (int m = 0; m < 4; ++m) { const int row = row0 + ai * HALF + m * 16; const size_t off = (size_t)row * DM + col0; float s = 0.f;
+#pragma unroll
+                for (int bj = 0; bj < 2; ++bj) { const f32x4 o0 = ldf4(base + off + bj * HALF) + acc[ai][bj][m][0], o1 = ldf4(base + off + bj * HALF + 4) + acc[ai][bj][m][1];
+                    stf4(out + off + bj * HALF, o0); stf4(out + off + bj * HALF + 4, o1);
+                    if (NRM) { st16(hb + off + bj * HALF, pack8(o0, o1)); s += sq8(o0, o1); } }
+                if (NRM) { { const int ln_ = fq * 16 + fr; s += shx(s, ln_, 16); s += shx(s, ln_, 32); }
+                    if (fq == 0) __hip_atomic_fetch_add(ssq2 + row, s, __ATOMIC_RELAXED, __HIP_MEMORY_SCOPE_AGENT); } }
     }
 };
 
 template <class Epi>
-__device__ __forceinline__ void gemm_phase(LAS unsigned char* lds, const Gemm g, const StaticOrder& S, const Epi& E) {
-    int tid_ = threadIdx.x; asm volatile("" : "+v"(tid_));
+__device__ __forceinline__ void gemm_phase(LAS unsigned char* lds, const Gemm g, const StaticOrder& S, const Epi& E, const int wv) {
+    const int tid_ = opaque_tid(wv);
     const int tid = tid_, wid = __builtin_amdgcn_readfirstlane(tid >> 6), lane = tid & 63, wr = wid >> 2, wc = wid & 3, fr = lane & 15, fq = lane >> 4;
     const int K = g.K, nt = K / BK;
     unsigned voffA[2], voffB[2];
 #pragma unroll
     for (int i = 0; i < 2; ++i) { int R, C; stage_rc(tid * 16 + i * 8192, R, C); const int Rb = Epi::PERM ? ((R & ~31) + perm32(R & 31)) : R;
-        voffA[i] = (unsigned)(R * K + C) * 2u; voffB[i] = (unsigned)(Rb * K + C) * 2u; }
+        voffA[i] = (unsigned)(R * g.lda + C) * 2u; voffB[i] = (unsigned)(Rb * K + C) * 2u; }
     const size_t kstep = (size_t)(BK * 2);
     const size_t hstep = (size_t)HALF * K * 2;
     const size_t tstep = 2 * hstep;
+    const size_t hstepA = (size_t)HALF * g.lda * 2, tstepA = 2 * hstepA;
     const unsigned ldsw = (unsigned)wid * 1024u;
     const int aoff = lds_byte(wr * 64 + fr, fq * 8), boff = lds_byte(wc * 32 + fr, fq * 8);
 #define PG8_SA(b, h) (((b) * 2 + (h)) * HTB)
@@ -201,25 +248,25 @@
 #pragma unroll
                 for (int n = 0; n < 2; ++n) acc[a][b][m][n] = (f32x4){0.f, 0.f, 0.f, 0.f};
     bf16x8 At[4][2], B0[2][2], B1[2][2];
-    const char* cA = (const char*)g.A + (size_t)cur.pm * tstep; const char* cB = (const char*)g.Bt + (size_t)cur.pn * tstep;
-    PG8_STAGE(PG8_SB(0, 0), cB, voffB); PG8_STAGE(PG8_SB(0, 1), cB + hstep, voffB); PG8_STAGE(PG8_SA(0, 0), cA, voffA); PG8_STAGE(PG8_SA(0, 1), cA + hstep, voffA);
+    const char* cA = (const char*)g.A + (size_t)cur.pm * tstepA; const char* cB = (const char*)g.Bt + (size_t)cur.pn * tstep;
+    PG8_STAGE(PG8_SB(0, 0), cB, voffB); PG8_STAGE(PG8_SB(0, 1), cB + hstep, voffB); PG8_STAGE(PG8_SA(0, 0), cA, voffA); PG8_STAGE(PG8_SA(0, 1), cA + hstepA, voffA);
     if (wr == 1) PG8_BAR;
     PG8_WAIT_V(2); PG8_BAR;
     PG8_STAGE(PG8_SB(1, 0), cB + kstep, voffB); PG8_STAGE(PG8_SA(1, 0), cA + kstep, voffA); PG8_STAGE(PG8_SB(1, 1), cB + hstep + kstep, voffB);
     PG8_WAIT_V(6); PG8_BAR;
     for (;;) {
         const bool has_next = S.next(ui + 1, nxt);
-        const char* nA = has_next ? (const char*)g.A + (size_t)nxt.pm * tstep : cA; const char* nB = has_next ? (const char*)g.Bt + (size_t)nxt.pn * tstep : cB;
+        const char* nA = has_next ? (const char*)g.A + (size_t)nxt.pm * tstepA : cA; const char* nB = has_next ? (const char*)g.Bt + (size_t)nxt.pn * tstep : cB;
         for (int t = 0; t < nt; t += 2) {
             const bool last = (t == nt - 2);
             const char* a1 = cA + (size_t)(t + 1) * kstep;
             const char* a2 = last ? nA : cA + (size_t)(t + 2) * kstep; const char* b2 = last ? nB : cB + (size_t)(t + 2) * kstep;
             const char* a3 = a2 + kstep; const char* b3 = b2 + kstep;
-            PG8_LDB(B0, 0, 0); PG8_LDB(B1, 0, 1); PG8_SCHED; PG8_LDA(At, 0, 0); PG8_STAGE(PG8_SA(1, 1), a1 + hstep, voffA);
+            PG8_LDB(B0, 0, 0); PG8_LDB(B1, 0, 1); PG8_SCHED; PG8_LDA(At, 0, 0); PG8_STAGE(PG8_SA(1, 1), a1 + hstepA, voffA);
             PG8_WAIT_V(8); PG8_WAIT_L(0); PG8_BAR; PG8_MMA(0, 0, At, B0); PG8_MMA(0, 1, At, B1); PG8_BAR; PG8_SCHED;
             PG8_LDA(At, 0, 1); PG8_STAGE(PG8_SB(0, 0), b2, voffB); PG8_STAGE(PG8_SB(0, 1), b2 + hstep, voffB); PG8_STAGE(PG8_SA(0, 0), a2, voffA);
             PG8_WAIT_V(8); PG8_WAIT_L(0); PG8_BAR; PG8_MMA(1, 0, At, B0); PG8_MMA(1, 1, At, B1); PG8_BAR; PG8_SCHED;
-            PG8_LDB(B0, 1, 0); PG8_LDB(B1, 1, 1); PG8_SCHED; PG8_LDA(At, 1, 0); PG8_STAGE(PG8_SA(0, 1), a2 + hstep, voffA);
+            PG8_LDB(B0, 1, 0); PG8_LDB(B1, 1, 1); PG8_SCHED; PG8_LDA(At, 1, 0); PG8_STAGE(PG8_SA(0, 1), a2 + hstepA, voffA);
             PG8_WAIT_V(8); PG8_WAIT_L(0); PG8_BAR; PG8_MMA(0, 0, At, B0); PG8_MMA(0, 1, At, B1); PG8_BAR; PG8_SCHED;
             PG8_LDA(At, 1, 1); PG8_STAGE(PG8_SB(1, 0), b3, voffB); PG8_STAGE(PG8_SB(1, 1), b3 + hstep, voffB); PG8_STAGE(PG8_SA(1, 0), a3, voffA);
             PG8_WAIT_V(8); PG8_WAIT_L(0); PG8_BAR; PG8_MMA(1, 0, At, B0); PG8_MMA(1, 1, At, B1); PG8_BAR; PG8_SCHED;
@@ -259,7 +306,7 @@
 #define SBAR() __builtin_amdgcn_sched_barrier(0)
 __device__ __forceinline__ int crow(int r, int hi) { return (r & 3) + 8 * (r >> 2) + 4 * hi; }
 __device__ __forceinline__ unsigned cvtpk(float lo, float hi) { unsigned r; asm volatile("v_cvt_pk_bf16_f32 %0, %1, %2" : "=v"(r) : "v"(lo), "v"(hi)); return r; }
-__device__ __forceinline__ bf16x8 ld8(const bf16_t* p) { return *reinterpret_cast<const bf16x8*>(p); }
+__device__ __forceinline__ bf16x8 ld8(const bf16_t* p) { return *(const GAS bf16x8*)p; }
 
 __device__ __forceinline__ void partialSM(f32x16& p0, f32x16& p1, float& m_reg, float& mn, float& alpha, const float C, const float thr) {
     float pmax = p0[0];
@@ -318,16 +365,16 @@
     pv_one<0>(o[0], vb, pa0, pa1, pa2, pa3); pv_one<1>(o[1], vb, pa0, pa1, pa2, pa3); pv_one<2>(o[2], vb, pa0, pa1, pa2, pa3); pv_one<3>(o[3], vb, pa0, pa1, pa2, pa3);
 }
 
-template <int RX, bool HOLDX, bool DIL>
+template <int RX, bool HOLDX, bool DIL, bool F32OUT>
 __device__ __forceinline__ void attn_unit(const bf16_t* __restrict__ Qb, long ldq,
                                           const bf16_t* __restrict__ Kh, const bf16_t* __restrict__ Vh, long ldk,
                                           const bf16_t* __restrict__ Kx, long ldkx,
                                           const int NT, const float SCALE,
                                           bf16_t* Ob, long ldo, float* Of, long ldof, float* Lse, long ldl,
-                                          const int q0, const int ssub, const float* biasL, char* lds) {
-    constexpr int NX = RX / 16, NQH = 8 + (HOLDX ? NX : 0);
+                                          const int q0, const int ssub, const float* biasL, char* lds, const int wv) {
+    constexpr int NX = RX / 16, NQH = 8 + (HOLDX ? NX - 1 : 0);
     constexpr int SHM_V = 64 * 128 * 2, SHM_K = 64 * 128 * 2, SHM_X = 64 * (RX ? RX : 8) * 2;
-    int tid_ = threadIdx.x; asm volatile("" : "+v"(tid_));
+    const int tid_ = opaque_tid(wv);
     const int tid = tid_, wid = tid >> 6, lane = tid & 63, r32 = lane & 31, hi = lane >> 5;
     char* V_lds = lds; char* K_lds = lds + 2 * SHM_V; char* X_lds = lds + 2 * SHM_V + 2 * SHM_K;
     float* ws = (float*)(lds + 2 * SHM_V + 2 * SHM_K + 2 * SHM_X) + wid * 64; float* li_l = ws; float* al_l = ws + 32;
@@ -360,7 +407,7 @@
         _Pragma("unroll") for (int x = 0; x < NX; ++x) { const int cb = (x * 16 + hi * 8) * 2; bf16x8 b0, b1; \
             if constexpr (RX == 64) { b0 = *reinterpret_cast<const bf16x8*>(Xb_ + XSWZ(r32, cb)); b1 = *reinterpret_cast<const bf16x8*>(Xb_ + XSWZ(32 + r32, cb)); } \
             else { b0 = *reinterpret_cast<const bf16x8*>(Xb_ + KSWZ(r32, cb)); b1 = *reinterpret_cast<const bf16x8*>(Xb_ + KSWZ(32 + r32, cb)); } \
-            bf16x8 qx; if constexpr (HOLDX) qx = qr[(8 + x) < NQH ? (8 + x) : 0]; else qx = ld8(Qw + (8 + x) * 16); \
+            bf16x8 qx; if ((8 + x) < NQH) qx = qr[(8 + x) < NQH ? (8 + x) : 0]; else qx = ld8(Qw + (8 + x) * 16); \
             P0 = __builtin_amdgcn_mfma_f32_32x32x16_bf16(b0, qx, P0, 0, 0, 0); P1 = __builtin_amdgcn_mfma_f32_32x32x16_bf16(b1, qx, P1, 0, 0, 0); } } while (0)
 #define MASK(P0, P1, t) do { if constexpr (DIL) { const int qq_ = q0 + wid * 32 + r32; const int kt_ = q0 - 64 + (t) * 64 + 4 * hi; \
         _Pragma("unroll") for (int r = 0; r < 16; ++r) { const int kk_ = kt_ + (r & 3) + 8 * (r >> 2); const int rel_ = kk_ - qq_; \
@@ -395,19 +442,19 @@
     float rli[16];
 #pragma unroll
     for (int r = 0; r < 16; ++r) rli[r] = __builtin_amdgcn_rcpf(li_l[crow(r, hi)]);
-    if constexpr (DIL) {
+    if constexpr (F32OUT) {
         float* Ow = Of + (long)(wid * 32) * ldof;
 #pragma unroll
         for (int r = 0; r < 16; ++r) { const int orow = crow(r, hi);
 #pragma unroll
-            for (int d0 = 0; d0 < 4; ++d0) Ow[(long)orow * ldof + d0 * 32 + r32] = o[d0][r] * rli[r]; }
-        if (hi == 0) Lse[(long)(wid * 32 + r32) * ldl] = m_reg * SCALE + __logf(l_reg);
+            for (int d0 = 0; d0 < 4; ++d0) *(GAS float*)(Ow + (long)orow * ldof + d0 * 32 + r32) = o[d0][r] * rli[r]; }
+        if (hi == 0) *(GAS float*)(Lse + (long)(wid * 32 + r32) * ldl) = m_reg * SCALE + __logf(l_reg);
     } else {
         bf16_t* Ow = Ob + (long)(wid * 32) * ldo;
 #pragma unroll
         for (int r = 0; r < 16; ++r) { const int orow = crow(r, hi);
 #pragma unroll
-            for (int d0 = 0; d0 < 4; ++d0) Ow[(long)orow * ldo + d0 * 32 + r32] = (bf16_t)(cvtpk(o[d0][r] * rli[r], 0.f) & 0xffffu); }
+            for (int d0 = 0; d0 < 4; ++d0) *(GAS bf16_t*)(Ow + (long)orow * ldo + d0 * 32 + r32) = (bf16_t)(cvtpk(o[d0][r] * rli[r], 0.f) & 0xffffu); }
     }
     __syncthreads();
 #undef ROWK
@@ -420,9 +467,9 @@
 }
 }
 
-__device__ __forceinline__ float wave_sum(float v) {
-#pragma unroll
-    for (int o = 1; o < 64; o <<= 1) v += __shfl_xor(v, o);
+__device__ __forceinline__ float wave_sum(float v, int lane) {
+#pragma unroll
+    for (int o = 1; o < 64; o <<= 1) v += shx(v, lane, o);
     return v;
 }
 __device__ __forceinline__ unsigned f2bf(float f) { unsigned u = __float_as_uint(f); return (u + 0x7fffu + ((u >> 16) & 1u)) >> 16; }
@@ -430,16 +477,17 @@
 __device__ __forceinline__ float bfbits2f(unsigned h) { return __uint_as_float(h << 16); }
 
 __device__ __forceinline__ int src_col(int mat, int n) {
-    if (mat == 0) return n < 1088 ? n : (n < 1280 ? -1 : n - 192);
+    if (mat == 0) { if (n >= 1024 && n < 1088) { const int p = n - 1024, j = p >> 3, e = p & 7; return 1024 + ((e < 4) ? (4 * j + e) : (32 + 4 * j + (e - 4))); }
+        return n < 1088 ? n : (n < 1280 ? -1 : n - 192); }
     if (mat == 1) { if (n < 1536) { return (n >> 7) * 192 + (n & 127); }
         const int cc = n - 1536, h = cc >> 6, p = cc & 63, j = p >> 3, e = p & 7; const int orig = (e < 4) ? (4 * j + e) : (32 + 4 * j + (e - 4)); return h * 192 + 128 + orig; }
     return n;
 }
-__device__ __forceinline__ void transpose_item(const float* W, int K, int Nsrc, int Ndst, bf16_t* WT, int mat, LAS float* scr, int item, int lane) {
+__device__ __forceinline__ void transpose_item(const float* W, int K, int Nsrc, int Ndst, bf16_t* WT, int mat, LAS float* scr, int item, int lane, const float* kscale = nullptr) {
     const int nblk = Ndst / 32, kb = item / nblk, nb = item % nblk, k0 = 64 * kb, n0 = 32 * nb;
     const int sc = src_col(mat, n0 + (lane & 31));
 #pragma unroll 8
-    for (int i = 0; i < 32; ++i) { const int kk = 2 * i + (lane >> 5); scr[kk * 33 + (lane & 31)] = (sc >= 0) ? W[(size_t)(k0 + kk) * Nsrc + sc] : 0.f; }
+    for (int i = 0; i < 32; ++i) { const int kk = 2 * i + (lane >> 5); float wv = (sc >= 0) ? W[(size_t)(k0 + kk) * Nsrc + sc] : 0.f; if (kscale) wv *= kscale[k0 + kk]; scr[kk * 33 + (lane & 31)] = wv; }
     asm volatile("s_waitcnt lgkmcnt(0)" ::: "memory");
     const int c = lane & 7;
 #pragma unroll
@@ -452,7 +500,7 @@
     const f32x4* xr = (const f32x4*)xrow + lane; f32x4 v[8]; float s = 0.f;
 #pragma unroll
     for (int j = 0; j < 8; ++j) { v[j] = xr[64 * j]; s += (v[j].x * v[j].x + v[j].y * v[j].y) + (v[j].z * v[j].z + v[j].w * v[j].w); }
-    const float rstd = rsqrtf(wave_sum(s) * (1.f / 2048.f) + EPS);
+    const float rstd = rsqrtf(wave_sum(s, lane) * (1.f / 2048.f) + EPS);
     const f32x4* gr = (const f32x4*)g + lane; u32x2* o8 = (u32x2*)orow + lane;
 #pragma unroll
     for (int j = 0; j < 8; ++j) { const f32x4 gg = gr[64 * j]; u32x2 w; w.x = pk2(v[j].x * rstd * gg.x, v[j].y * rstd * gg.y); w.y = pk2(v[j].z * rstd * gg.z, v[j].w * rstd * gg.w); o8[64 * j] = w; }
@@ -461,7 +509,7 @@
     f32x4* xr = (f32x4*)xrow + lane; f32x4 v[8]; float s = 0.f;
 #pragma unroll
     for (int j = 0; j < 8; ++j) { v[j] = xr[64 * j]; s += (v[j].x * v[j].x + v[j].y * v[j].y) + (v[j].z * v[j].z + v[j].w * v[j].w); }
-    const float rstd = rsqrtf(wave_sum(s) * (1.f / 2048.f) + EPS);
+    const float rstd = rsqrtf(wave_sum(s, lane) * (1.f / 2048.f) + EPS);
     const f32x4* gr = (const f32x4*)g + lane;
 #pragma unroll
     for (int j = 0; j < 8; ++j) { const f32x4 gg = gr[64 * j]; xr[64 * j] = v[j] * rstd * gg; }
@@ -471,7 +519,8 @@
     extern __shared__ __attribute__((aligned(16))) unsigned char lds[];
     cg::grid_group grid = cg::this_grid();
     const int G = gridDim.x, bx = blockIdx.x, NGW = G * 8;
-#define OPQ() int tid_ = threadIdx.x; asm volatile("" : "+v"(tid_)); const int tid = tid_, lane = tid & 63, wave = __builtin_amdgcn_readfirstlane(tid >> 6), gw = bx * 8 + wave; (void)tid; (void)lane; (void)gw; WSP()
+    const int wv_s = __builtin_amdgcn_readfirstlane((int)threadIdx.x >> 6);
+#define OPQ() const int tid_ = opaque_tid(wv_s); const int tid = tid_, lane = tid & 63, wave = __builtin_amdgcn_readfirstlane(tid >> 6), gw = bx * 8 + wave; (void)tid; (void)lane; (void)gw; WSP()
     LAS unsigned char* ldsl = (LAS unsigned char*)lds;
 #define WSP() unsigned char* ws = P.ws; asm volatile("" : "+s"(ws))
 #define ROPE ((const f32x2*)(ws + WS_ROPE))
@@ -503,6 +552,10 @@
 #define OMEM ((bf16_t*)(ws + WS_OMEM))
 #define TMP ((float*)(ws + WS_TMP))
 #define MERG ((bf16_t*)(ws + WS_MERG))
+#define SSQ ((float*)(ws + WS_SSQ))
+#define SSQ2 ((float*)(ws + WS_SSQ2))
+#define MLP ((float*)(ws + WS_MLP))
+#define MLSE ((float*)(ws + WS_MLSE))
 
     {
         OPQ();
@@ -512,14 +565,14 @@
         for (int it = gw; it < NITEMS; it += NGW) {
             int r = it;
             if (r < I0) { transpose_item(P.in[6], 2048, 12864, NPROJ, WIN, 0, scr, r, lane); continue; } r -= I0;
-            if (r < I1) { transpose_item(P.in[8], 512, NQ, NQ, WUQ, 1, scr, r, lane); continue; } r -= I1;
-            if (r < I2) { transpose_item(P.in[10], 512, NKV, NKV, WUKV, 2, scr, r, lane); continue; } r -= I2;
+            if (r < I1) { transpose_item(P.in[8], 512, NQ, NQ, WUQ, 1, scr, r, lane, P.in[7]); continue; } r -= I1;
+            if (r < I2) { transpose_item(P.in[10], 512, NKV, NKV, WUKV, 2, scr, r, lane, P.in[9]); continue; } r -= I2;
             if (r < I3) { transpose_item(P.in[12], 2048, 2048, 2048, WMKV, 2, scr, r, lane); continue; } r -= I3;
             if (r < I4) { transpose_item(P.in[13], 1536, 2048, 2048, WBM, 2, scr, r, lane); continue; } r -= I4;
             if (r < I5) { transpose_item(P.in[14], 512, 2048, 2048, WBD, 2, scr, r, lane); continue; } r -= I5;
             if (r < I6) { transpose_item(P.in[15], 1024, 2048, 2048, WBX, 2, scr, r, lane); continue; } r -= I6;
             if (r < I7) { transpose_item(P.in[16], 2048, 2048, 2048, WOUT, 2, scr, r, lane); continue; } r -= I7;
-            if (r < I8) { transpose_item(P.in[18], 2048, 8192, 8192, WUP, 2, scr, r, lane); continue; } r -= I8;
+            if (r < I8) { transpose_item(P.in[18], 2048, 8192, 8192, WUP, 2, scr, r, lane, P.in[17]); continue; } r -= I8;
             transpose_item(P.in[19], 8192, 2048, 2048, WDN, 2, scr, r, lane);
         }
         for (int idx = bx * 512 + tid; idx < 8192 * 32; idx += G * 512) {
@@ -543,46 +596,32 @@
         const float* xin = (ch < 2) ? P.in[0] + (size_t)ch * MC * DM : P.in[1] + (size_t)(ch - 2) * MC * DM;
         float* xout = P.out + (size_t)ch * MC * DM;
         const int S = (ch < 2) ? 8192 : 4096;
-        { OPQ(); for (int m = gw; m < MC; m += NGW) norm_row_bf16(xin + (size_t)m * DM, P.in[5], H + (size_t)m * DM, lane); }
-        grid.sync();
-        if ((PH & 8) && ch == 0) { WSP(); pg8::Gemm g{MEMN, WMKV, NMEMROWS, 2048, 2048}; pg8::StaticOrder So; So.init(NMEMROWS, 2048, G, G - 1 - bx);
-            pg8::EpiStore<0> E{MEMKV, 2048}; pg8::gemm_phase(ldsl, g, So, E); }
-        if (PH & 8) { WSP(); pg8::Gemm g{H, WIN, MC, NPROJ, 2048}; pg8::StaticOrder So; So.init(MC, NPROJ, G, bx);
-          pg8::EpiStore<0> E{PROJ, NPROJ}; pg8::gemm_phase(ldsl, g, So, E); }
-        grid.sync();
-        { OPQ();
-        for (int m = gw; m < MC; m += NGW) {
-            const bf16_t* pr = PROJ + (size_t)m * NPROJ;
-            {   const u32x4 w = *((const u32x4*)(pr + OFF_CQ) + lane); float v[8]; float s = 0.f;
-#pragma unroll
-                for (int e = 0; e < 4; ++e) { v[2 * e] = __uint_as_float(w[e] << 16); v[2 * e + 1] = __uint_as_float(w[e] & 0xffff0000u); s += v[2 * e] * v[2 * e] + v[2 * e + 1] * v[2 * e + 1]; }
-                const float rstd = rsqrtf(wave_sum(s) * (1.f / 512.f) + EPS); const f32x4* gp = (const f32x4*)(P.in[7]) + 2 * lane; const f32x4 g0 = gp[0], g1 = gp[1];
-                u32x4 o; o.x = pk2(v[0] * rstd * g0.x, v[1] * rstd * g0.y); o.y = pk2(v[2] * rstd * g0.z, v[3] * rstd * g0.w); o.z = pk2(v[4] * rstd * g1.x, v[5] * rstd * g1.y); o.w = pk2(v[6] * rstd * g1.z, v[7] * rstd * g1.w);
-                *((u32x4*)(CQ + (size_t)m * 512) + lane) = o; }
-            {   const u32x4 w = *((const u32x4*)(pr + OFF_CKV) + lane); float v[8]; float s = 0.f;
-#pragma unroll
-                for (int e = 0; e < 4; ++e) { v[2 * e] = __uint_as_float(w[e] << 16); v[2 * e + 1] = __uint_as_float(w[e] & 0xffff0000u); s += v[2 * e] * v[2 * e] + v[2 * e + 1] * v[2 * e + 1]; }
-                const float rstd = rsqrtf(wave_sum(s) * (1.f / 512.f) + EPS); const f32x4* gp = (const f32x4*)(P.in[9]) + 2 * lane; const f32x4 g0 = gp[0], g1 = gp[1];
-                u32x4 o; o.x = pk2(v[0] * rstd * g0.x, v[1] * rstd * g0.y); o.y = pk2(v[2] * rstd * g0.z, v[3] * rstd * g0.w); o.z = pk2(v[4] * rstd * g1.x, v[5] * rstd * g1.y); o.w = pk2(v[6] * rstd * g1.z, v[7] * rstd * g1.w);
-                *((u32x4*)(CKV + (size_t)m * 512) + lane) = o; }
-            if (lane < 32) { const float x1 = bfbits2f(pr[OFF_KR + lane]), x2 = bfbits2f(pr[OFF_KR + 32 + lane]); const int pos = m & (S - 1);
-                const f32x2 cs = ROPE[(size_t)pos * 32 + lane]; const int j = lane >> 2, e = lane & 3;
-                KPE[(size_t)m * 64 + 8 * j + e] = (bf16_t)f2bf(x1 * cs.x - x2 * cs.y); KPE[(size_t)m * 64 + 8 * j + 4 + e] = (bf16_t)f2bf(x2 * cs.x + x1 * cs.y); }
-        } }
-        grid.sync();
-        if (PH & 16) { WSP(); pg8::Gemm g{CQ, WUQ, MC, NQ, 512}; pg8::StaticOrder So; So.init(MC, NQ, G, bx);
-          pg8::EpiQRope E{QB, ROPE, S - 1}; pg8::gemm_phase(ldsl, g, So, E); }
-        if (PH & 32) { WSP(); pg8::Gemm g{CKV, WUKV, MC, NKV, 512}; pg8::StaticOrder So; So.init(MC, NKV, G, (bx + 128) % G);
-          pg8::EpiStore<0> E{KVB, NKV}; pg8::gemm_phase(ldsl, g, So, E); }
-        grid.sync();
-        for (int u = bx; u < 1024; u += G) {
+        { OPQ(); for (int m = gw; m < MC; m += NGW) { norm_row_bf16(xin + (size_t)m * DM, P.in[5], H + (size_t)m * DM, lane);
+            if (lane < 2) SSQ[m * 2 + lane] = 0.f; if (lane == 2) SSQ2[m] = 0.f; } }
+        grid.sync();
+        if ((PH & 8) && ch == 0) { WSP(); pg8::Gemm g{MEMN, WMKV, NMEMROWS, 2048, 2048, 2048}; pg8::StaticOrder So; So.init(NMEMROWS, 2048, G, G - 1 - bx);
+            pg8::EpiStore<0, false> E{MEMKV, 2048, nullptr, 0, 0.f}; pg8::gemm_phase(ldsl, g, So, E, wv_s); }
+        if (PH & 8) { WSP(); pg8::Gemm g{H, WIN, MC, NPROJ, 2048, 2048}; pg8::StaticOrder So; So.init(MC, NPROJ, G, bx);
+          pg8::EpiProj E{PROJ, SSQ, KPE, ROPE, S - 1}; pg8::gemm_phase(ldsl, g, So, E, wv_s); }
+        grid.sync();
+        if (PH & 16) { WSP(); pg8::Gemm g{PROJ + OFF_CQ, WUQ, MC, NQ, 512, NPROJ}; pg8::StaticOrder So; So.init(MC, NQ, G, bx);
+          pg8::EpiQRope E{QB, ROPE, S - 1, SSQ}; pg8::gemm_phase(ldsl, g, So, E, wv_s); }
+        if (PH & 32) { WSP(); pg8::Gemm g{PROJ + OFF_CKV, WUKV, MC, NKV, 512, NPROJ}; pg8::StaticOrder So; So.init(MC, NKV, G, (bx + 128) % G);
+          pg8::EpiStore<0, true> E{KVB, NKV, SSQ + 1, 2, 1.f / 512.f}; pg8::gemm_phase(ldsl, g, So, E, wv_s); }
+        grid.sync();
+        for (int u = bx; u < 1152; u += G) {
             OPQ();
-            if ((PH & 1) && u < 384) {
+            if ((PH & 1) && u < 256) {
                 const int h = u >> 5, qb = u & 31, rowq = qb * 256, seqbase = (rowq / S) * S;
-                att::attn_unit<64, true, false>(QB + (size_t)rowq * NQ + h * 192, NQ, KVB + (size_t)seqbase * NKV + h * 256, KVB + (size_t)seqbase * NKV + h * 256 + 128, NKV,
-                    KPE + (size_t)seqbase * 64, 64, S / 64, 0.07216878364870322f, OMLA + (size_t)rowq * 1536 + h * 128, 1536, nullptr, 0, nullptr, 0, 0, 0, nullptr, (char*)lds);
-            } else if ((PH & 2) && u >= 384 && u < 768) {
-                const int v = u - 384, g = v >> 7, w = v & 127, hh = w >> 5, x = w & 31;
+                att::attn_unit<64, true, false, false>(QB + (size_t)rowq * NQ + h * 192, NQ, KVB + (size_t)seqbase * NKV + h * 256, KVB + (size_t)seqbase * NKV + h * 256 + 128, NKV,
+                    KPE + (size_t)seqbase * 64, 64, S / 64, 0.07216878364870322f, OMLA + (size_t)rowq * 1536 + h * 128, 1536, nullptr, 0, nullptr, 0, 0, 0, nullptr, (char*)lds, wv_s);
+            } else if ((PH & 1) && u >= 256 && u < 512) {
+                const int v = u - 256, half = v & 1, w = v >> 1, h4 = w >> 5, h = 8 + h4, qb = w & 31, rowq = qb * 256, seqbase = (rowq / S) * S, kr0 = seqbase + half * (S / 2);
+                att::attn_unit<64, true, false, true>(QB + (size_t)rowq * NQ + h * 192, NQ, KVB + (size_t)kr0 * NKV + h * 256, KVB + (size_t)kr0 * NKV + h * 256 + 128, NKV,
+                    KPE + (size_t)kr0 * 64, 64, S / 128, 0.07216878364870322f, nullptr, 0, MLP + ((size_t)half * MC + rowq) * 512 + h4 * 128, 512,
+                    MLSE + ((size_t)half * MC + rowq) * 4 + h4, 4, 0, 0, nullptr, (char*)lds, wv_s);
+            } else if ((PH & 2) && u >= 512 && u < 896) {
+                const int v = u - 512, g = v >> 7, w = v & 127, hh = w >> 5, x = w & 31;
                 const int per = S / 256, sq = x / per, y = x % per, r = (g == 0) ? 1 : (g == 1 ? 4 : 16), nblk = per / r, c = y / nblk, qb = y % nblk;
                 const int seqbase = sq * S, ssub = S / r, q0 = qb * 256;
                 float* bl = (float*)(lds + LDS_BIAS_OFF);
@@ -590,15 +629,15 @@
                 __syncthreads();
                 const size_t tok0 = (size_t)seqbase + c;
                 const bf16_t* kb = PROJ + tok0 * NPROJ + OFF_DIL + 1536 + g * 512 + hh * 128;
-                att::attn_unit<0, false, true>(PROJ + (tok0 + (size_t)r * q0) * NPROJ + OFF_DIL + g * 512 + hh * 128, (long)r * NPROJ, kb, kb + 1536, (long)r * NPROJ,
+                att::attn_unit<0, false, true, true>(PROJ + (tok0 + (size_t)r * q0) * NPROJ + OFF_DIL + g * 512 + hh * 128, (long)r * NPROJ, kb, kb + 1536, (long)r * NPROJ,
                     nullptr, 0, 6, 0.08838834764831845f, nullptr, 0, ODG + ((size_t)g * MC + tok0 + (size_t)r * q0) * 512 + hh * 128, (long)r * 512,
-                    LSEB + ((size_t)g * MC + tok0 + (size_t)r * q0) * 4 + hh, (long)r * 4, q0, ssub, bl, (char*)lds);
-            } else if ((PH & 4) && u >= 768) {
-                const int v = u - 768, vh = v & 1, w = v >> 1, h = w >> 5, qb = w & 31, rowq = qb * 256;
+                    LSEB + ((size_t)g * MC + tok0 + (size_t)r * q0) * 4 + hh, (long)r * 4, q0, ssub, bl, (char*)lds, wv_s);
+            } else if ((PH & 4) && u >= 896) {
+                const int v = u - 896, vh = v & 1, w = v >> 1, h = w >> 5, qb = w & 31, rowq = qb * 256;
                 const int bg = (ch < 2) ? ch : 2 + (ch - 2) * 2 + rowq / 4096;
                 const bf16_t* kb = MEMKV + (size_t)bg * 256 * 2048 + h * 256;
-                att::attn_unit<128, false, false>(PROJ + (size_t)rowq * NPROJ + OFF_XQ + h * 256, NPROJ, kb, kb + 1024 + vh * 128, 2048, kb + 128, 2048, 4, 0.0625f,
-                    OMEM + (size_t)rowq * 1024 + h * 256 + vh * 128, 1024, nullptr, 0, nullptr, 0, 0, 0, nullptr, (char*)lds);
+                att::attn_unit<128, false, false, false>(PROJ + (size_t)rowq * NPROJ + OFF_XQ + h * 256, NPROJ, kb, kb + 1024 + vh * 128, 2048, kb + 128, 2048, 4, 0.0625f,
+                    OMEM + (size_t)rowq * 1024 + h * 256 + vh * 128, 1024, nullptr, 0, nullptr, 0, 0, 0, nullptr, (char*)lds, wv_s);
             }
         }
         grid.sync();
@@ -615,25 +654,30 @@
             for (int g = 0; g < 3; ++g) { const f32x4* op = (const f32x4*)(ODG + ((size_t)g * MC + m) * 512) + 2 * lane; a0 += op[0] * (wgt[g] * inv); a1 += op[1] * (wgt[g] * inv); }
             u32x4 o; o.x = pk2(a0.x, a0.y); o.y = pk2(a0.z, a0.w); o.z = pk2(a1.x, a1.y); o.w = pk2(a1.z, a1.w);
             *((u32x4*)(ODIL + (size_t)m * 512) + lane) = o;
+            {
+                const float l0 = MLSE[((size_t)0 * MC + m) * 4 + hh], l1 = MLSE[((size_t)1 * MC + m) * 4 + hh]; const float mx2 = fmaxf(l0, l1);
+                const float w0 = __expf(l0 - mx2), w1 = __expf(l1 - mx2), iv = 1.f / (w0 + w1);
+                const f32x4* p0 = (const f32x4*)(MLP + ((size_t)0 * MC + m) * 512) + 2 * lane; const f32x4* p1 = (const f32x4*)(MLP + ((size_t)1 * MC + m) * 512) + 2 * lane;
+                const f32x4 b0 = p0[0] * (w0 * iv) + p1[0] * (w1 * iv), b1 = p0[1] * (w0 * iv) + p1[1] * (w1 * iv);
+                u32x4 o2; o2.x = pk2(b0.x, b0.y); o2.y = pk2(b0.z, b0.w); o2.z = pk2(b1.x, b1.y); o2.w = pk2(b1.z, b1.w);
+                *((u32x4*)(OMLA + (size_t)m * 1536 + 1024) + lane) = o2; }
         } }
-        if (PH & 64) { WSP(); pg8::Gemm g{OMLA, WBM, MC, 2048, 1536}; pg8::StaticOrder So; So.init(MC, 2048, G, bx);
-          pg8::EpiGate<0> E{PROJ + OFF_GATE, TMP, MERG}; pg8::gemm_phase(ldsl, g, So, E); }
-        grid.sync();
-        if (PH & 128) { WSP(); pg8::Gemm g{ODIL, WBD, MC, 2048, 512}; pg8::StaticOrder So; So.init(MC, 2048, G, bx);
-          pg8::EpiGate<1> E{PROJ + OFF_GATE + 2048, TMP, MERG}; pg8::gemm_phase(ldsl, g, So, E); }
-        if (PH & 256) { WSP(); pg8::Gemm g{OMEM, WBX, MC, 2048, 1024}; pg8::StaticOrder So; So.init(MC, 2048, G, bx);
-          pg8::EpiGate<2> E{PROJ + OFF_GATE + 4096, TMP, MERG}; pg8::gemm_phase(ldsl, g, So, E); }
-        grid.sync();
-        if (PH & 512) { WSP(); pg8::Gemm g{MERG, WOUT, MC, 2048, 2048}; pg8::StaticOrder So; So.init(MC, 2048, G, bx);
-          pg8::EpiResid E{xin, xout}; pg8::gemm_phase(ldsl, g, So, E); }
-        grid.sync();
-        { OPQ(); for (int m = gw; m < MC; m += NGW) norm_row_bf16(xout + (size_t)m * DM, P.in[17], H + (size_t)m * DM, lane); }
-        grid.sync();
-        if (PH & 1024) { WSP(); pg8::Gemm g{H, WUP, MC, DFF, 2048}; pg8::StaticOrder So; So.init(MC, DFF, G, bx);
-          pg8::EpiStore<1> E{UPACT, DFF}; pg8::gemm_phase(ldsl, g, So, E); }
-        grid.sync();
-        if (PH & 2048) { WSP(); pg8::Gemm g{UPACT, WDN, MC, 2048, DFF}; pg8::StaticOrder So; So.init(MC, 2048, G, bx);
-          pg8::EpiResid E{xout, xout}; pg8::gemm_phase(ldsl, g, So, E); }
+        if (PH & 64) { WSP(); pg8::Gemm g{OMLA, WBM, MC, 2048, 1536, 1536}; pg8::StaticOrder So; So.init(MC, 2048, G, bx);
+          pg8::EpiGate<0> E{PROJ + OFF_GATE, TMP, MERG}; pg8::gemm_phase(ldsl, g, So, E, wv_s); }
+        grid.sync();
+        if (PH & 128) { WSP(); pg8::Gemm g{ODIL, WBD, MC, 2048, 512, 512}; pg8::StaticOrder So; So.init(MC, 2048, G, bx);
+          pg8::EpiGate<1> E{PROJ + OFF_GATE + 2048, TMP, MERG}; pg8::gemm_phase(ldsl, g, So, E, wv_s); }
+        if (PH & 256) { WSP(); pg8::Gemm g{OMEM, WBX, MC, 2048, 1024, 1024}; pg8::StaticOrder So; So.init(MC, 2048, G, bx);
+          pg8::EpiGate<2> E{PROJ + OFF_GATE + 4096, TMP, MERG}; pg8::gemm_phase(ldsl, g, So, E, wv_s); }
+        grid.sync();
+        if (PH & 512) { WSP(); pg8::Gemm g{MERG, WOUT, MC, 2048, 2048, 2048}; pg8::StaticOrder So; So.init(MC, 2048, G, bx);
+          pg8::EpiResid<true> E{xin, xout, H, SSQ2}; pg8::gemm_phase(ldsl, g, So, E, wv_s); }
+        grid.sync();
+        if (PH & 1024) { WSP(); pg8::Gemm g{H, WUP, MC, DFF, 2048, 2048}; pg8::StaticOrder So; So.init(MC, DFF, G, bx);
+          pg8::EpiStore<1, true> E{UPACT, DFF, SSQ2, 1, 1.f / 2048.f}; pg8::gemm_phase(ldsl, g, So, E, wv_s); }
+        grid.sync();
+        if (PH & 2048) { WSP(); pg8::Gemm g{UPACT, WDN, MC, 2048, DFF, DFF}; pg8::StaticOrder So; So.init(MC, 2048, G, bx);
+          pg8::EpiResid<false> E{xout, xout, nullptr, nullptr}; pg8::gemm_phase(ldsl, g, So, E, wv_s); }
         grid.sync();
         { OPQ(); for (int m = gw; m < MC; m += NGW) norm_row_f32(xout + (size_t)m * DM, P.in[20], lane); }
     }
```

Measured after the change: 11.43 ms. 1.04x faster.
